# Performance work log

Measured on AMD Instinct MI355X. Metric: run time of the kernel, lower is better.

The kernel has to match this reference:

```python
"""One inference step of a hybrid diffusion / flow-matching backbone (context-as-prefix, adaLN).

Each of the DEPTH layers runs three token mixers in parallel on the same RMS-normalised,
adaLN-modulated input, all fed by ONE combined input projection:
  A) 2-D neighbourhood attention over the latent grid (8 heads x 64) with a learned per-head
     relative-position bias; latent queries additionally attend to ALL context keys in the same softmax.
  B) multi-scale pooling mixer (4 channel groups, centred mean windows 2/4/8/16, minus token).
  C) Conformer convolution module (GLU -> depthwise conv width 31 -> LayerNorm -> swish).
Each branch is projected to D_MODEL, merged with per-channel sigmoid gates (from the input), then one
output projection; gated residual; then a SwiGLU FFN sub-layer; one final RMSNorm.
Context tokens use c_ctx for modulation and only see context tokens; latent tokens use c.

Inputs:
  x_prompt (BATCH, SEQ, D_MODEL)        context tokens of new requests (group i)
  x_sample (DEC_BATCH, DEC_SEQ, D_MODEL) noisy latent tokens (group ii), grid width GRID_W
  cache_k, cache_v (DEC_BATCH, DEPTH, PAST_LEN, NA_HEADS, NA_HEAD_DIM) cached context keys / values
  c (DEC_BATCH, D_MODEL) conditioning vectors; c_ctx (D_MODEL,) learned context conditioning
  followed by the per-layer weights (stacked over DEPTH) and final_g.
Output tuple:
  (y_prompt (BATCH, SEQ, D_MODEL),
   y_sample (DEC_BATCH, DEC_SEQ, D_MODEL),
   new_k (BATCH, DEPTH, SEQ, NA_HEADS, NA_HEAD_DIM),
   new_v (BATCH, DEPTH, SEQ, NA_HEADS, NA_HEAD_DIM))
"""
import jax, jax.numpy as jnp
from jax import lax
import numpy as np

D_MODEL = 1024
BATCH = 16
SEQ = 256
DEPTH = 4
DEC_BATCH = 2
DEC_SEQ = 1024
PAST_LEN = 256

GRID_W = 64
NA_HEADS = 8
NA_HEAD_DIM = D_MODEL // 16
NA_WIDTH = NA_HEADS * NA_HEAD_DIM
NA_KH = 8
NA_KW = 16
POOL_WINDOWS = (2, 4, 8, 16)
POOL_GROUPS = 4
POOL_WIDTH = D_MODEL // 4
POOL_GROUP_DIM = POOL_WIDTH // POOL_GROUPS
CONV_WIDTH = D_MODEL // 4
CONV_K = 31
N_BRANCH = 3
N_IN = 3 * NA_WIDTH + POOL_WIDTH + 2 * CONV_WIDTH + N_BRANCH * D_MODEL
FFN_HIDDEN = ((8 * D_MODEL + 3 * 256 - 1) // (3 * 256)) * 256
N_MOD = 6
EPS = 1e-6
NEG_INF = -1e30


def _rmsnorm(x, g):
    xf = x.astype(jnp.float32)
    y = xf * lax.rsqrt(jnp.mean(xf * xf, axis=-1, keepdims=True) + EPS)
    return (y * g.astype(jnp.float32)).astype(x.dtype)


def _layernorm(x, g, b):
    xf = x.astype(jnp.float32)
    mu = jnp.mean(xf, axis=-1, keepdims=True)
    xc = xf - mu
    y = xc * lax.rsqrt(jnp.mean(xc * xc, axis=-1, keepdims=True) + EPS)
    return (y * g.astype(jnp.float32) + b.astype(jnp.float32)).astype(x.dtype)


def _modulation(cond, w_mod, b_mod):
    m = jax.nn.silu(cond) @ w_mod + b_mod
    return jnp.split(m[:, None, :], N_MOD, axis=-1)


def _split_in(u):
    B, L, _ = u.shape
    bounds = np.cumsum([NA_WIDTH, NA_WIDTH, NA_WIDTH, POOL_WIDTH, 2 * CONV_WIDTH]).tolist()
    q, k, v, p_in, c_in, g_in = jnp.split(u, bounds, axis=-1)
    shp = (B, L, NA_HEADS, NA_HEAD_DIM)
    return q.reshape(shp), k.reshape(shp), v.reshape(shp), p_in, c_in, g_in


def _context_attention(q, k, v):
    B, L, H, dh = q.shape
    s = jnp.einsum('bqhd,bkhd->bhqk', q, k).astype(jnp.float32) * (dh ** -0.5)
    p = jax.nn.softmax(s, axis=-1).astype(v.dtype)
    return jnp.einsum('bhqk,bkhd->bqhd', p, v).reshape(B, L, H * dh)


def _neighbourhood_attention(q, k, v, k_ctx, v_ctx, rpb):
    B, L, H, dh = q.shape
    rows = L // GRID_W
    kh = min(NA_KH, rows)
    r = jnp.arange(rows)
    row_start = jnp.clip(r - kh // 2, 0, rows - kh)
    row_idx = row_start[:, None] + jnp.arange(kh)[None, :]
    c = jnp.arange(GRID_W)
    col_start = jnp.clip(c - NA_KW // 2, 0, GRID_W - NA_KW)
    col_in = (c[None, :] >= col_start[:, None]) & (c[None, :] < col_start[:, None] + NA_KW)
    qg = q.reshape(B, rows, GRID_W, H, dh)
    kg = k.reshape(B, rows, GRID_W, H, dh)[:, row_idx]
    vg = v.reshape(B, rows, GRID_W, H, dh)[:, row_idx]
    scale = dh ** -0.5
    s_loc = jnp.einsum('brqhd,brjkhd->bhrqjk', qg, kg).astype(jnp.float32) * scale
    ri = (row_idx - r[:, None]) + NA_KH - 1
    ci = jnp.clip(c[None, :] - c[:, None], -(NA_KW - 1), NA_KW - 1) + NA_KW - 1
    bias = rpb[:, ri[:, None, :, None], ci[None, :, None, :]]
    s_loc = jnp.where(col_in[None, None, None, :, None, :],
                      s_loc + bias[None].astype(jnp.float32), NEG_INF)
    s_ctx = jnp.einsum('brqhd,bchd->bhrqc', qg, k_ctx).astype(jnp.float32) * scale
    n_loc = kh * GRID_W
    s = jnp.concatenate([s_loc.reshape(B, H, rows, GRID_W, n_loc), s_ctx], axis=-1)
    p = jax.nn.softmax(s, axis=-1)
    p_loc = p[..., :n_loc].reshape(B, H, rows, GRID_W, kh, GRID_W).astype(v.dtype)
    p_ctx = p[..., n_loc:].astype(v.dtype)
    o = (jnp.einsum('bhrqjk,brjkhd->brqhd', p_loc, vg)
         + jnp.einsum('bhrqc,bchd->brqhd', p_ctx, v_ctx))
    return o.reshape(B, L, H * dh)


def _pool_mixer(p_in, w_pool, pool_scale):
    B, L, C = p_in.shape
    pf = p_in.astype(jnp.float32)
    cs = jnp.concatenate([jnp.zeros((B, 1, C), jnp.float32), lax.cumsum(pf, axis=1)], axis=1)
    t = jnp.arange(L)
    outs = []
    for g, w in enumerate(POOL_WINDOWS):
        lo = jnp.clip(t - w // 2, 0, L)
        hi = jnp.clip(t - w // 2 + w, 0, L)
        seg = cs[:, :, g * POOL_GROUP_DIM:(g + 1) * POOL_GROUP_DIM]
        cnt = (hi - lo).astype(jnp.float32)[None, :, None]
        outs.append((seg[:, hi] - seg[:, lo]) / cnt)
    pooled = (jnp.concatenate(outs, axis=-1) - pf).astype(p_in.dtype)
    y = jnp.einsum('blgc,gcd->blgd', pooled.reshape(B, L, POOL_GROUPS, POOL_GROUP_DIM), w_pool)
    return y.reshape(B, L, POOL_WIDTH) * pool_scale


def _conv_mixer(c_in, w_dw, b_dw, conv_norm_g, conv_norm_b):
    a, g = jnp.split(c_in, 2, axis=-1)
    h = a * jax.nn.sigmoid(g)
    h = lax.conv_general_dilated(h, w_dw[:, None, :], window_strides=(1,),
                                 padding=[(CONV_K // 2, CONV_K // 2)],
                                 dimension_numbers=('NWC', 'WIO', 'NWC'),
                                 feature_group_count=CONV_WIDTH) + b_dw
    h = _layernorm(h, conv_norm_g, conv_norm_b)
    return jax.nn.silu(h)


def _layer(x, mod, k_ctx, v_ctx, norm1_g, norm2_g, w_in, b_gate, rpb, w_oa, w_pool, pool_scale,
           w_ob, w_dw, b_dw, conv_norm_g, conv_norm_b, w_oc, w_out, w_gu, w_down):
    shift1, scale1, gate1, shift2, scale2, gate2 = mod
    B, L, D = x.shape
    h = _rmsnorm(x, norm1_g) * (1 + scale1) + shift1
    u = h @ w_in
    q, k, v, p_in, c_in, g_in = _split_in(u)
    if k_ctx is None:
        y_a = _context_attention(q, k, v)
        kv_out = (k, v)
    else:
        y_a = _neighbourhood_attention(q, k, v, k_ctx, v_ctx, rpb)
        kv_out = None
    y_a = y_a @ w_oa
    y_b = _pool_mixer(p_in, w_pool, pool_scale) @ w_ob
    y_c = _conv_mixer(c_in, w_dw, b_dw, conv_norm_g, conv_norm_b) @ w_oc
    gates = jax.nn.sigmoid(g_in + b_gate).reshape(B, L, N_BRANCH, D)
    merged = gates[:, :, 0] * y_a + gates[:, :, 1] * y_b + gates[:, :, 2] * y_c
    x = x + gate1 * (merged @ w_out)
    h2 = _rmsnorm(x, norm2_g) * (1 + scale2) + shift2
    a, b = jnp.split(h2 @ w_gu, 2, axis=-1)
    x = x + gate2 * ((jax.nn.silu(a) * b) @ w_down)
    return x, kv_out


def setup_inputs(seed: int = 0) -> dict:
    key = jax.random.key(seed)
    ks = jax.random.split(key, 32)

    def nrm(k, shape, scale):
        return scale * jax.random.normal(k, shape, jnp.float32)

    D = D_MODEL
    kv_shape = (DEC_BATCH, DEPTH, PAST_LEN, NA_HEADS, NA_HEAD_DIM)
    return {
        "x_prompt": nrm(ks[0], (BATCH, SEQ, D), 1.0),
        "x_sample": nrm(ks[1], (DEC_BATCH, DEC_SEQ, D), 1.0),
        "cache_k": nrm(ks[2], kv_shape, 1.0),
        "cache_v": nrm(ks[3], kv_shape, 1.0),
        "c": nrm(ks[4], (DEC_BATCH, D), 1.0),
        "c_ctx": nrm(ks[5], (D,), 1.0),
        "w_mod": nrm(ks[6], (DEPTH, D, N_MOD * D), 0.5 * D ** -0.5),
        "b_mod": nrm(ks[7], (DEPTH, N_MOD * D), 0.02),
        "norm1_g": 1.0 + nrm(ks[8], (DEPTH, D), 0.05),
        "norm2_g": 1.0 + nrm(ks[9], (DEPTH, D), 0.05),
        "w_in": nrm(ks[10], (DEPTH, D, N_IN), D ** -0.5),
        "b_gate": nrm(ks[11], (DEPTH, N_BRANCH * D), 0.02),
        "rpb": nrm(ks[12], (DEPTH, NA_HEADS, 2 * NA_KH - 1, 2 * NA_KW - 1), 0.1),
        "w_oa": nrm(ks[13], (DEPTH, NA_WIDTH, D), NA_WIDTH ** -0.5),
        "w_pool": nrm(ks[14], (DEPTH, POOL_GROUPS, POOL_GROUP_DIM, POOL_GROUP_DIM), POOL_GROUP_DIM ** -0.5),
        "pool_scale": 1.0 + nrm(ks[15], (DEPTH, POOL_WIDTH), 0.05),
        "w_ob": nrm(ks[16], (DEPTH, POOL_WIDTH, D), POOL_WIDTH ** -0.5),
        "w_dw": nrm(ks[17], (DEPTH, CONV_K, CONV_WIDTH), CONV_K ** -0.5),
        "b_dw": nrm(ks[18], (DEPTH, CONV_WIDTH), 0.02),
        "conv_norm_g": 1.0 + nrm(ks[19], (DEPTH, CONV_WIDTH), 0.05),
        "conv_norm_b": nrm(ks[20], (DEPTH, CONV_WIDTH), 0.02),
        "w_oc": nrm(ks[21], (DEPTH, CONV_WIDTH, D), CONV_WIDTH ** -0.5),
        "w_out": nrm(ks[22], (DEPTH, D, D), D ** -0.5),
        "w_gu": nrm(ks[23], (DEPTH, D, 2 * FFN_HIDDEN), D ** -0.5),
        "w_down": nrm(ks[24], (DEPTH, FFN_HIDDEN, D), FFN_HIDDEN ** -0.5),
        "final_g": 1.0 + nrm(ks[25], (D,), 0.05),
    }


def reference(x_prompt, x_sample, cache_k, cache_v, c, c_ctx, w_mod, b_mod, norm1_g, norm2_g,
              w_in, b_gate, rpb, w_oa, w_pool, pool_scale, w_ob, w_dw, b_dw, conv_norm_g,
              conv_norm_b, w_oc, w_out, w_gu, w_down, final_g):
    xp = x_prompt
    xs = x_sample
    ks_out, vs_out = [], []
    for l in range(DEPTH):
        prm = dict(norm1_g=norm1_g[l], norm2_g=norm2_g[l], w_in=w_in[l], b_gate=b_gate[l],
                   rpb=rpb[l], w_oa=w_oa[l], w_pool=w_pool[l], pool_scale=pool_scale[l],
                   w_ob=w_ob[l], w_dw=w_dw[l], b_dw=b_dw[l], conv_norm_g=conv_norm_g[l],
                   conv_norm_b=conv_norm_b[l], w_oc=w_oc[l], w_out=w_out[l], w_gu=w_gu[l],
                   w_down=w_down[l])
        mod_ctx = _modulation(c_ctx[None, :], w_mod[l], b_mod[l])
        mod_lat = _modulation(c, w_mod[l], b_mod[l])
        xp, kv = _layer(xp, mod_ctx, None, None, **prm)
        xs, _ = _layer(xs, mod_lat, cache_k[:, l], cache_v[:, l], **prm)
        ks_out.append(kv[0])
        vs_out.append(kv[1])
    y_prompt = _rmsnorm(xp, final_g)
    y_sample = _rmsnorm(xs, final_g)
    new_k = jnp.stack(ks_out, axis=1)
    new_v = jnp.stack(vs_out, axis=1)
    return (y_prompt, y_sample, new_k, new_v)
```

## Files before the change

### kernel.hip

```cpp
#include <hip/hip_runtime.h>
#include <cstdio>
#include <cstdint>

#ifndef MK_PER_PHASE
#define MK_PER_PHASE 0
#endif

#ifndef MK_REPEAT
#define MK_REPEAT 0
#endif
#define MK_REPS(bit) ((MK_REPEAT >> (bit)) & 1 ? 2 : 1)
#ifndef MK_VAR
#define MK_VAR 0
#endif

constexpr int D = 1024, MP = 4096, MS = 2048, M = MP + MS, DEPTH = 4;
constexpr int NIN = 5376, FFN = 2816, NGU = 2 * FFN, NMOD = 6 * D;
constexpr int NAW = 512, PW = 256, CW = 256, CONVK = 31;
constexpr float EPS = 1e-6f;
constexpr float LOG2E = 1.4426950408889634f;
constexpr float QSCALE = 0.125f * LOG2E;

constexpr size_t MiB = 1u << 20;
constexpr size_t WS_CTL = 0, CTL_ZERO_BYTES = 5 * MiB / 4;
constexpr int CW_BAR = 4096;
constexpr int CF_MODRAW = 16384;
constexpr int CF_C1 = CF_MODRAW + DEPTH * 3 * NMOD;
constexpr int CF_C2 = CF_C1 + DEPTH * 3 * NIN;
constexpr int CF_RSS = CF_C2 + DEPTH * 3 * NGU;
constexpr int CF_END = CF_RSS + 9 * M;
static_assert((size_t)CF_END * 4 <= CTL_ZERO_BYTES, "control region");
constexpr size_t WS_MODT = 2 * MiB;
constexpr size_t WS_WIN = 4 * MiB;
constexpr size_t WS_WGU = 46 * MiB;
constexpr size_t WS_WDN = 90 * MiB;
constexpr size_t WS_WBR = 112 * MiB;
constexpr size_t WS_WOUT = 120 * MiB;
constexpr size_t WS_X = 128 * MiB;
constexpr size_t WS_XG = 152 * MiB;
constexpr size_t WS_Q = 164 * MiB, WS_K = 170 * MiB;
constexpr size_t WS_VT = 176 * MiB;
constexpr size_t WS_KC = 182 * MiB;
constexpr size_t WS_VTC = 184 * MiB;
constexpr size_t WS_PIN = 186 * MiB;
constexpr size_t WS_CIN = 189 * MiB;
constexpr size_t WS_G = 195 * MiB;
constexpr size_t WS_ABR = 231 * MiB;
constexpr size_t WS_MF = 243 * MiB;
constexpr size_t WS_MB = 267 * MiB;
constexpr size_t WS_ACT = 279 * MiB;
constexpr size_t WS_END = 312 * MiB;
constexpr size_t VT_SAMPLE_OFF = (size_t)16 * 8 * 64 * 256;

constexpr size_t OUT_Y = 0, OUT_K = (size_t)M * D, OUT_V = OUT_K + (size_t)16 * DEPTH * 256 * 512;

#define GAS __attribute__((address_space(1)))
#define LAS __attribute__((address_space(3)))
typedef unsigned short bf16_t;
typedef short bf16x8 __attribute__((ext_vector_type(8)));
typedef float f32x4 __attribute__((ext_vector_type(4)));
typedef float f32x2 __attribute__((ext_vector_type(2)));
typedef float f32x16 __attribute__((ext_vector_type(16)));
typedef unsigned u32x4 __attribute__((ext_vector_type(4)));
typedef unsigned u32x2 __attribute__((ext_vector_type(2)));
typedef __bf16 bf16x2_t __attribute__((ext_vector_type(2)));
#define LDS_WAIT() asm volatile("s_waitcnt lgkmcnt(0)" ::: "memory")

__device__ __forceinline__ unsigned pk2(float lo, float hi) { f32x2 v = {lo, hi}; bf16x2_t b = __builtin_convertvector(v, bf16x2_t); return __builtin_bit_cast(unsigned, b); }
__device__ __forceinline__ u32x4 pk8(f32x4 a, f32x4 b) { u32x4 w; w.x = pk2(a[0], a[1]); w.y = pk2(a[2], a[3]); w.z = pk2(b[0], b[1]); w.w = pk2(b[2], b[3]); return w; }
__device__ __forceinline__ float bf_lo(unsigned w) { return __uint_as_float(w << 16); }
__device__ __forceinline__ float bf_hi(unsigned w) { return __uint_as_float(w & 0xffff0000u); }
__device__ __forceinline__ float sigmoidf_(float x) { return __builtin_amdgcn_rcpf(1.0f + __builtin_amdgcn_exp2f(-LOG2E * x)); }
__device__ __forceinline__ float wave_sum(float v) {
#pragma unroll
    for (int o = 1; o < 64; o <<= 1) v += __shfl_xor(v, o);
    return v;
}
__device__ __forceinline__ int pos_of_key(int t) { return (t & ~12) | ((t & 4) << 1) | ((t & 8) >> 1); }
__device__ __forceinline__ int mod_row_of_pm(int pm) { return pm < 16 ? 0 : 1 + ((pm - 16) >> 2); }

namespace pg8 {
constexpr int BM = 256, BK = 64, HALF = 128, HTB = HALF * BK * 2  , STAGE_BYTES = 8 * HTB, NXCD = 8, WGM = 3;
__host__ __device__ __forceinline__ int lds_byte(int r, int c) { return r * 128 + ((((c >> 3) ^ (r >> 1)) & 7) << 4) + (c & 7) * 2; }
__host__ __device__ __forceinline__ void stage_rc(int b, int& R, int& C) { R = b >> 7; C = (((b >> 4) ^ (R >> 1)) & 7) * 8; }
__host__ __device__ __forceinline__ int perm32(int rho) { const int n = rho >> 4, i = rho & 15; return 8 * (i >> 2) + 4 * n + (i & 3); }

struct Unit { int pm, pn, k0, nt, kind, half; };
struct Gemm { const bf16_t* A; const bf16_t* Bt; int lda, ldb; };

struct TileOrder {
    int nM, nN, nwg, G, c, nt;
    __device__ void init(int M_, int N_, int K_, int G_, int c_) { nM = M_ / BM; nN = N_ / BM; nwg = nM * nN; G = G_; c = c_; nt = K_ / BK; }
    __device__ bool next(int i, Unit& u) const {
        const long L = (long)i * G + c; if (L >= nwg) return false;
        int wgid = (int)L; { const int q = nwg / NXCD, r = nwg % NXCD, xcd = wgid % NXCD, off = wgid / NXCD; wgid = (xcd < r ? xcd * (q + 1) : r * (q + 1) + (xcd - r) * q) + off; }
        const int nig = WGM * nN, gid = wgid / nig, fm = gid * WGM, gsz = (nM - fm) < WGM ? (nM - fm) : WGM;
        u.pm = fm + ((wgid % nig) % gsz); u.pn = (wgid % nig) / gsz; u.k0 = 0; u.nt = nt; u.kind = 0; u.half = 0; return true;
    }
};
struct TileOrderGU {
    int nM, nN, nwg, nw, c, nt;
    __device__ void init(int M_, int N_, int K_, int nw_, int c_) { nM = M_ / BM; nN = N_ / BM; nwg = nM * nN; nw = nw_; c = c_; nt = K_ / BK; }
    __device__ __forceinline__ void done(const Unit&, int) const {}
    __device__ void tile_of(int L, Unit& u) const {
        const int wgid = (L % NXCD) * (nwg / NXCD) + L / NXCD;
        const int nig = 3 * nN, gid = wgid / nig, fm = gid * 3;
        u.pm = fm + ((wgid % nig) % 3); u.pn = (wgid % nig) / 3; u.k0 = 0; u.nt = nt; u.kind = 0;
    }
    __device__ bool next(int i, Unit& u) const {
        if (c >= nw || i > 2) return false;
        if (i < 2) { tile_of(i * nw + c, u); u.half = 0; return true; }
        const int j = c >> 3, per = (nwg - 2 * nw) / NXCD;
        if (j >= 2 * per) return false;
        tile_of(2 * nw + (j >> 1) * NXCD + (c & 7), u); u.half = 1 + (j & 1); return true;
    }
};

struct PanelOrder {
    int c, nseg, ka, na, kb, nb, kc, nc;
    __device__ bool next(int i, Unit& u) const {
        if (c >= 96 || i >= nseg) return false;
        const int T = (c & 7) * 12 + (c >> 3);
        u.pm = T >> 2; u.pn = T & 3; u.k0 = i == 0 ? ka : (i == 1 ? kb : kc); u.nt = i == 0 ? na : (i == 1 ? nb : nc); u.kind = i; u.half = 0; return true;
    }
};

template <class Epi, class Sched>
__device__ __forceinline__ void gemm_phase(LAS unsigned char* lds, const Gemm g, const Sched& S, const Epi& E) {
    int tid = threadIdx.x; asm volatile("" : "+v"(tid));
    const int wid = __builtin_amdgcn_readfirstlane(tid >> 6), lane = tid & 63, wr = wid >> 2, wc = wid & 3, fr = lane & 15, fq = lane >> 4;
    unsigned voffA[2], voffB[2];
#pragma unroll
    for (int i = 0; i < 2; ++i) { int R, C; stage_rc(tid * 16 + i * 8192, R, C); const int Rb = (R & ~31) + perm32(R & 31);
        voffA[i] = (unsigned)(R * g.lda + C) * 2u; voffB[i] = (unsigned)(Rb * g.ldb + C) * 2u; }
    const size_t kstep = (size_t)(BK * 2);
    const size_t hstepA = (size_t)HALF * g.lda * 2, hstepB = (size_t)HALF * g.ldb * 2;
    const size_t tstepA = 2 * hstepA, tstepB = 2 * hstepB;
    const unsigned ldsw = (unsigned)wid * 1024u;
    const int aoffk[2] = {lds_byte(wr * 64 + fr, fq * 8), lds_byte(wr * 64 + fr, fq * 8 + 32)}, boffk[2] = {lds_byte(wc * 32 + fr, fq * 8), lds_byte(wc * 32 + fr, fq * 8 + 32)};
#define PG8_SA(b, h) (((b) * 2 + (h)) * HTB)
#define PG8_SB(b, h) ((4 + (b) * 2 + (h)) * HTB)
#define PG8_STAGE(bufoff, gbase, voff) do { _Pragma("unroll") for (int _i = 0; _i < 2; ++_i) \
        __builtin_amdgcn_global_load_lds((const unsigned*)((const char*)(gbase) + (voff)[_i]), (LAS unsigned*)(lds + (bufoff) + ldsw + _i * 8192), 16, 0, 0); } while (0)
#define PG8_LDA(dst, b, h) do { _Pragma("unroll") for (int m = 0; m < 4; ++m) _Pragma("unroll") for (int k = 0; k < 2; ++k) dst[m][k] = *(const LAS bf16x8*)(lds + PG8_SA(b, h) + aoffk[k] + m * 2048); } while (0)
#define PG8_LDB(dst, b, h) do { _Pragma("unroll") for (int n = 0; n < 2; ++n) _Pragma("unroll") for (int k = 0; k < 2; ++k) dst[n][k] = *(const LAS bf16x8*)(lds + PG8_SB(b, h) + boffk[k] + n * 2048); } while (0)
#define PG8_MMA(ai, bj, At, Bt) do { __builtin_amdgcn_s_setprio(1); _Pragma("unroll") for (int m = 0; m < 4; ++m) _Pragma("unroll") for (int n = 0; n < 2; ++n) _Pragma("unroll") for (int k = 0; k < 2; ++k) \
        acc[ai][bj][m][n] = __builtin_amdgcn_mfma_f32_16x16x32_bf16(Bt[n][k], At[m][k], acc[ai][bj][m][n], 0, 0, 0); __builtin_amdgcn_s_setprio(0); } while (0)
#define PG8_WAIT_V(n) asm volatile("s_waitcnt vmcnt(" #n ")" ::: "memory")
#define PG8_WAIT_L(n) asm volatile("s_waitcnt lgkmcnt(" #n ")" ::: "memory")
#define PG8_BAR __builtin_amdgcn_s_barrier()
#define PG8_SCHED __builtin_amdgcn_sched_barrier(0)
    Unit cur, nxt; int ui = 0;
    if (!S.next(0, cur)) return;
    f32x4 acc[2][2][4][2];
#pragma unroll
    for (int a = 0; a < 2; ++a)
#pragma unroll
        for (int b = 0; b < 2; ++b)
#pragma unroll
            for (int m = 0; m < 4; ++m)
#pragma unroll
                for (int n = 0; n < 2; ++n) acc[a][b][m][n] = (f32x4){0.f, 0.f, 0.f, 0.f};
    bf16x8 At[4][2], B0[2][2], B1[2][2];
    const char* cA = (const char*)g.A + (size_t)cur.pm * tstepA + (size_t)cur.k0 * 2; const char* cB = (const char*)g.Bt + (size_t)cur.pn * tstepB + (size_t)cur.k0 * 2;
    PG8_STAGE(PG8_SB(0, 0), cB, voffB); PG8_STAGE(PG8_SB(0, 1), cB + hstepB, voffB); PG8_STAGE(PG8_SA(0, 0), cA, voffA); PG8_STAGE(PG8_SA(0, 1), cA + hstepA, voffA);
    if (wr == 1) PG8_BAR;
    PG8_WAIT_V(2); PG8_BAR;
    PG8_STAGE(PG8_SB(1, 0), cB + kstep, voffB); PG8_STAGE(PG8_SA(1, 0), cA + kstep, voffA); PG8_STAGE(PG8_SB(1, 1), cB + hstepB + kstep, voffB);
    PG8_WAIT_V(6); PG8_BAR;
    for (;;) {
        const bool has_next = S.next(ui + 1, nxt);
        const char* nA = has_next ? (const char*)g.A + (size_t)nxt.pm * tstepA + (size_t)nxt.k0 * 2 : cA; const char* nB = has_next ? (const char*)g.Bt + (size_t)nxt.pn * tstepB + (size_t)nxt.k0 * 2 : cB;
        const int nt = cur.nt;
        const bool do0 = cur.half != 2, do1 = cur.half != 1;
        for (int t = 0; t < nt; t += 2) {
            const bool last = (t == nt - 2);
            const char* a1 = cA + (size_t)(t + 1) * kstep;
            const char* a2 = last ? nA : cA + (size_t)(t + 2) * kstep; const char* b2 = last ? nB : cB + (size_t)(t + 2) * kstep;
            const char* a3 = a2 + kstep; const char* b3 = b2 + kstep;
            PG8_LDB(B0, 0, 0); PG8_LDB(B1, 0, 1); PG8_SCHED; PG8_LDA(At, 0, 0); PG8_STAGE(PG8_SA(1, 1), a1 + hstepA, voffA);
            PG8_WAIT_V(8); PG8_WAIT_L(0); PG8_BAR; if (do0) { PG8_MMA(0, 0, At, B0); PG8_MMA(0, 1, At, B1); } PG8_BAR; PG8_SCHED;
            PG8_LDA(At, 0, 1); PG8_STAGE(PG8_SB(0, 0), b2, voffB); PG8_STAGE(PG8_SB(0, 1), b2 + hstepB, voffB); PG8_STAGE(PG8_SA(0, 0), a2, voffA);
            PG8_WAIT_V(8); PG8_WAIT_L(0); PG8_BAR; if (do1) { PG8_MMA(1, 0, At, B0); PG8_MMA(1, 1, At, B1); } PG8_BAR; PG8_SCHED;
            PG8_LDB(B0, 1, 0); PG8_LDB(B1, 1, 1); PG8_SCHED; PG8_LDA(At, 1, 0); PG8_STAGE(PG8_SA(0, 1), a2 + hstepA, voffA);
            PG8_WAIT_V(8); PG8_WAIT_L(0); PG8_BAR; if (do0) { PG8_MMA(0, 0, At, B0); PG8_MMA(0, 1, At, B1); } PG8_BAR; PG8_SCHED;
            PG8_LDA(At, 1, 1); PG8_STAGE(PG8_SB(1, 0), b3, voffB); PG8_STAGE(PG8_SB(1, 1), b3 + hstepB, voffB); PG8_STAGE(PG8_SA(1, 0), a3, voffA);
            PG8_WAIT_V(8); PG8_WAIT_L(0); PG8_BAR; if (do1) { PG8_MMA(1, 0, At, B0); PG8_MMA(1, 1, At, B1); } PG8_BAR; PG8_SCHED;
        }
        if (wr == 0) PG8_BAR;
        E(acc, cur, wr, wc, fr, fq);
        if (!has_next) break;
#pragma unroll
        for (int a = 0; a < 2; ++a)
#pragma unroll
            for (int b = 0; b < 2; ++b)
#pragma unroll
                for (int m = 0; m < 4; ++m)
#pragma unroll
                    for (int n = 0; n < 2; ++n) acc[a][b][m][n] = (f32x4){0.f, 0.f, 0.f, 0.f};
        cur = nxt; cA = nA; cB = nB; ++ui;
        if (wr == 1) PG8_BAR;
    }
    PG8_WAIT_V(0);
    PG8_BAR;
#undef PG8_SA
#undef PG8_SB
#undef PG8_STAGE
#undef PG8_LDA
#undef PG8_LDB
#undef PG8_MMA
#undef PG8_WAIT_V
#undef PG8_WAIT_L
#undef PG8_BAR
#undef PG8_SCHED
}
}

typedef f32x4 Acc[2][2][4][2];

struct EpiIn {
    const float* rss; const float* c1; const float* bgate;
    bf16_t *Q, *K, *Vt, *Pin, *Cin, *G; float *outk, *outv;
    __device__ __forceinline__ void operator()(const Acc& acc, const pg8::Unit& u, int wr, int wc, int fr, int fq) const {
        const int pn = u.pn, pm = u.pm, mr = mod_row_of_pm(pm);
        const int cb = pn * 256 + wc * 32 + 8 * fq;
        f32x4 cv[2][2];
#pragma unroll
        for (int bj = 0; bj < 2; ++bj)
#pragma unroll
            for (int n = 0; n < 2; ++n) { cv[bj][n] = *(const f32x4*)(c1 + (size_t)mr * NIN + cb + bj * 128 + 4 * n);
                if (pn >= 9) cv[bj][n] += *(const f32x4*)(bgate + (cb - 2304) + bj * 128 + 4 * n); }
        float rinvs[2][4];
#pragma unroll
        for (int ai = 0; ai < 2; ++ai)
#pragma unroll
            for (int m = 0; m < 4; ++m) rinvs[ai][m] = rss[pm * 256 + ai * 128 + wr * 64 + m * 16 + fr];
#pragma unroll
        for (int ai = 0; ai < 2; ++ai)
#pragma unroll
            for (int m = 0; m < 4; ++m) {
                const int row = pm * 256 + ai * 128 + wr * 64 + m * 16 + fr;
                const float rinv = 1.0f / sqrtf(rinvs[ai][m] * (1.0f / D) + EPS);
#pragma unroll
                for (int bj = 0; bj < 2; ++bj) {
                    const int col = cb + bj * 128;
                    f32x4 v0 = acc[ai][bj][m][0] * rinv + cv[bj][0], v1 = acc[ai][bj][m][1] * rinv + cv[bj][1];
                    if (pn < 2) {
                        *(u32x4*)(Q + (size_t)row * NAW + col) = pk8(v0 * QSCALE, v1 * QSCALE);
                    } else if (pn < 4) {
                        const int c = col - 512;
                        *(u32x4*)(K + (size_t)row * NAW + c) = pk8(v0, v1);
                        if (pm < 16) { float* o = outk + ((size_t)(pm * DEPTH * 256 + (row & 255))) * 512 + c; __builtin_nontemporal_store(v0, (f32x4*)o); __builtin_nontemporal_store(v1, (f32x4*)(o + 4)); }
                    } else if (pn < 6) {
                        const int c = col - 1024, h = c >> 6, d = c & 63;
                        if (pm < 16) { float* o = outv + ((size_t)(pm * DEPTH * 256 + (row & 255))) * 512 + c; __builtin_nontemporal_store(v0, (f32x4*)o); __builtin_nontemporal_store(v1, (f32x4*)(o + 4)); }
                        bf16_t* vb; int L;
                        if (pm < 16) { L = 256; vb = Vt + ((size_t)((pm * 8 + h) * 64 + d)) * 256 + pos_of_key(row & 255); }
                        else { const int rs = row - MP, bs = rs >> 10; L = 1024; vb = Vt + VT_SAMPLE_OFF + ((size_t)((bs * 8 + h) * 64 + d)) * 1024 + pos_of_key(rs & 1023); }
                        const u32x4 w = pk8(v0, v1);
                        vb[0] = (bf16_t)(w.x & 0xffff); vb[(size_t)L] = (bf16_t)(w.x >> 16); vb[(size_t)2 * L] = (bf16_t)(w.y & 0xffff); vb[(size_t)3 * L] = (bf16_t)(w.y >> 16);
                        vb[(size_t)4 * L] = (bf16_t)(w.z & 0xffff); vb[(size_t)5 * L] = (bf16_t)(w.z >> 16); vb[(size_t)6 * L] = (bf16_t)(w.w & 0xffff); vb[(size_t)7 * L] = (bf16_t)(w.w >> 16);
                    } else if (pn == 6) {
                        *(u32x4*)(Pin + (size_t)row * PW + (col - 1536)) = pk8(v0, v1);
                    } else if (pn < 9) {
                        *(u32x4*)(Cin + (size_t)row * 512 + (col - 1792)) = pk8(v0, v1);
                    } else {
#pragma unroll
                        for (int e = 0; e < 4; ++e) { v0[e] = sigmoidf_(v0[e]); v1[e] = sigmoidf_(v1[e]); }
                        *(u32x4*)(G + (size_t)row * 3072 + (col - 2304)) = pk8(v0, v1);
                    }
                }
                asm volatile("" ::: "memory");
            }
    }
};

struct EpiBranch {
    const bf16_t* G; float* mf; bf16_t* mb;
    __device__ __forceinline__ void operator()(const Acc& acc, const pg8::Unit& u, int wr, int wc, int fr, int fq) const {
        const int cb = u.pn * 256 + wc * 32 + 8 * fq, kind = u.kind;
#pragma unroll
        for (int ai = 0; ai < 2; ++ai)
#pragma unroll
            for (int m = 0; m < 4; ++m) {
                const int row = u.pm * 256 + ai * 128 + wr * 64 + m * 16 + fr;
#pragma unroll
                for (int bj = 0; bj < 2; ++bj) {
                    const int col = cb + bj * 128;
                    const u32x4 gw = *(const u32x4*)(G + (size_t)row * 3072 + kind * 1024 + col);
                    f32x4 v0 = acc[ai][bj][m][0], v1 = acc[ai][bj][m][1];
                    v0[0] *= bf_lo(gw.x); v0[1] *= bf_hi(gw.x); v0[2] *= bf_lo(gw.y); v0[3] *= bf_hi(gw.y);
                    v1[0] *= bf_lo(gw.z); v1[1] *= bf_hi(gw.z); v1[2] *= bf_lo(gw.w); v1[3] *= bf_hi(gw.w);
                    float* sp = mf + (size_t)row * D + col;
                    if (kind > 0) { v0 += *(const f32x4*)sp; v1 += *(const f32x4*)(sp + 4); }
                    if (kind < 2) { *(f32x4*)sp = v0; *(f32x4*)(sp + 4) = v1; }
                    else *(u32x4*)(mb + (size_t)row * D + col) = pk8(v0, v1);
                }
                asm volatile("" ::: "memory");
            }
    }
};

struct EpiRes {
    float* x; bf16_t* xg; const float* gate; const float* gsn; float* rssn;
    __device__ __forceinline__ void operator()(const Acc& acc, const pg8::Unit& u, int wr, int wc, int fr, int fq) const {
        const int mr = mod_row_of_pm(u.pm), cb = u.pn * 256 + wc * 32 + 8 * fq;
        float ss[2][4];
#pragma unroll
        for (int ai = 0; ai < 2; ++ai)
#pragma unroll
            for (int m = 0; m < 4; ++m) ss[ai][m] = 0.f;
#pragma unroll
        for (int bj = 0; bj < 2; ++bj) {
            const int col = cb + bj * 128;
            const f32x4 gt0 = *(const f32x4*)(gate + (size_t)mr * 6 * D + col), gt1 = *(const f32x4*)(gate + (size_t)mr * 6 * D + col + 4);
            const f32x4 gs0 = *(const f32x4*)(gsn + (size_t)mr * 6 * D + col), gs1 = *(const f32x4*)(gsn + (size_t)mr * 6 * D + col + 4);
#pragma unroll
            for (int ai = 0; ai < 2; ++ai)
#pragma unroll
                for (int m = 0; m < 4; ++m) {
                    const int row = u.pm * 256 + ai * 128 + wr * 64 + m * 16 + fr;
                    float* xp = x + (size_t)row * D + col;
                    f32x4 x0 = *(const f32x4*)xp, x1 = *(const f32x4*)(xp + 4);
                    x0 += gt0 * acc[ai][bj][m][0]; x1 += gt1 * acc[ai][bj][m][1];
                    *(f32x4*)xp = x0; *(f32x4*)(xp + 4) = x1;
                    ss[ai][m] += (x0[0] * x0[0] + x0[1] * x0[1]) + (x0[2] * x0[2] + x0[3] * x0[3]) + (x1[0] * x1[0] + x1[1] * x1[1]) + (x1[2] * x1[2] + x1[3] * x1[3]);
                    *(u32x4*)(xg + (size_t)row * D + col) = pk8(x0 * gs0, x1 * gs1);
                    asm volatile("" ::: "memory");
                }
        }
#pragma unroll
        for (int ai = 0; ai < 2; ++ai)
#pragma unroll
            for (int m = 0; m < 4; ++m) {
                float s = ss[ai][m];
                s += __shfl_xor(s, 16); s += __shfl_xor(s, 32);
                if (fq == 0) atomicAdd(rssn + u.pm * 256 + ai * 128 + wr * 64 + m * 16 + fr, s);
            }
    }
};

struct EpiGU {
    const float* rss; const float* c2; bf16_t* act;
    __device__ __forceinline__ void operator()(const Acc& acc, const pg8::Unit& u, int wr, int wc, int fr, int fq) const {
        const int mr = mod_row_of_pm(u.pm), ca0 = u.pn * 128 + wc * 32 + 8 * fq;
        f32x4 ca[2], cbv[2];
#pragma unroll
        for (int n = 0; n < 2; ++n) { ca[n] = *(const f32x4*)(c2 + (size_t)mr * NGU + ca0 + 4 * n); cbv[n] = *(const f32x4*)(c2 + (size_t)mr * NGU + FFN + ca0 + 4 * n); }
        float rinvs[2][4];
#pragma unroll
        for (int ai = 0; ai < 2; ++ai)
#pragma unroll
            for (int m = 0; m < 4; ++m) rinvs[ai][m] = rss[u.pm * 256 + ai * 128 + wr * 64 + m * 16 + fr];
#pragma unroll
        for (int ai = 0; ai < 2; ++ai)
#pragma unroll
            for (int m = 0; m < 4; ++m) {
                if (u.half == 2 - ai) continue;
                const int row = u.pm * 256 + ai * 128 + wr * 64 + m * 16 + fr;
                const float rinv = 1.0f / sqrtf(rinvs[ai][m] * (1.0f / D) + EPS);
                f32x4 o[2];
#pragma unroll
                for (int n = 0; n < 2; ++n) {
                    const f32x4 a = acc[ai][0][m][n] * rinv + ca[n], b = acc[ai][1][m][n] * rinv + cbv[n];
#pragma unroll
                    for (int e = 0; e < 4; ++e) o[n][e] = a[e] * sigmoidf_(a[e]) * b[e];
                }
                *(u32x4*)(act + (size_t)row * FFN + ca0) = pk8(o[0], o[1]);
                asm volatile("" ::: "memory");
            }
    }
};

namespace g192 {
constexpr int TM = 192, TN = 128, BK = 64, ABYTES = TM * BK * 2, BBYTES = TN * BK * 2, SBYTES = ABYTES + BBYTES;
typedef f32x4 Acc6[6][2];
template <class Epi>
__device__ __forceinline__ void gemm(LAS unsigned char* lds, const bf16_t* A, int lda, const bf16_t* Bt, int ldb, int pm, int pn, int nt, const Epi& E) {
    int tid = threadIdx.x; asm volatile("" : "+v"(tid));
    const int wid = __builtin_amdgcn_readfirstlane(tid >> 6), lane = tid & 63, wr = wid >> 2, wc = wid & 3, fr = lane & 15, fq = lane >> 4;
    unsigned voffA[3], voffB[2];
#pragma unroll
    for (int i = 0; i < 3; ++i) { int R, C; pg8::stage_rc((wid + 8 * i) * 1024 + lane * 16, R, C); voffA[i] = (unsigned)(R * lda + C) * 2u; }
#pragma unroll
    for (int i = 0; i < 2; ++i) { int R, C; pg8::stage_rc((wid + 8 * i) * 1024 + lane * 16, R, C); const int Rb = (R & ~31) + pg8::perm32(R & 31); voffB[i] = (unsigned)(Rb * ldb + C) * 2u; }
    const char* gA = (const char*)(A + (size_t)pm * TM * lda); const char* gB = (const char*)(Bt + (size_t)pn * TN * ldb);
    const unsigned ldsw = (unsigned)wid * 1024u;
    const int aoffk[2] = {pg8::lds_byte(wr * 96 + fr, fq * 8), pg8::lds_byte(wr * 96 + fr, fq * 8 + 32)}, boffk[2] = {ABYTES + pg8::lds_byte(wc * 32 + fr, fq * 8), ABYTES + pg8::lds_byte(wc * 32 + fr, fq * 8 + 32)};
#define G192_STAGE(slot, t) do { \
        _Pragma("unroll") for (int _i = 0; _i < 3; ++_i) __builtin_amdgcn_global_load_lds((const unsigned*)(gA + (size_t)(t) * (BK * 2) + voffA[_i]), (LAS unsigned*)(lds + (slot) * SBYTES + ldsw + _i * 8192), 16, 0, 0); \
        _Pragma("unroll") for (int _i = 0; _i < 2; ++_i) __builtin_amdgcn_global_load_lds((const unsigned*)(gB + (size_t)(t) * (BK * 2) + voffB[_i]), (LAS unsigned*)(lds + (slot) * SBYTES + ABYTES + ldsw + _i * 8192), 16, 0, 0); } while (0)
#define G192_WAIT_V(n) asm volatile("s_waitcnt vmcnt(" #n ")" ::: "memory")
#define G192_WAIT_L(n) asm volatile("s_waitcnt lgkmcnt(" #n ")" ::: "memory")
    f32x4 acc[6][2], tot[6][2];
#pragma unroll
    for (int m = 0; m < 6; ++m)
#pragma unroll
        for (int n = 0; n < 2; ++n) { acc[m][n] = (f32x4){0.f, 0.f, 0.f, 0.f}; tot[m][n] = (f32x4){0.f, 0.f, 0.f, 0.f}; }
    G192_STAGE(0, 0); G192_STAGE(1, 1); G192_STAGE(2, 2);
    G192_WAIT_V(10); __builtin_amdgcn_s_barrier();
#pragma unroll 1
    for (int t = 0; t < nt; ++t) {
        const int slot = t & 3;
        if (t + 3 < nt) G192_STAGE((t + 3) & 3, t + 3);
        bf16x8 At[6][2], Bf[2][2];
        const LAS unsigned char* sb = lds + slot * SBYTES;
#pragma unroll
        for (int n = 0; n < 2; ++n)
#pragma unroll
            for (int k = 0; k < 2; ++k) Bf[n][k] = *(const LAS bf16x8*)(sb + boffk[k] + n * 2048);
#pragma unroll
        for (int m = 0; m < 6; ++m)
#pragma unroll
            for (int k = 0; k < 2; ++k) At[m][k] = *(const LAS bf16x8*)(sb + aoffk[k] + m * 2048);
        G192_WAIT_L(0);
        __builtin_amdgcn_s_setprio(1);
#pragma unroll
        for (int m = 0; m < 6; ++m)
#pragma unroll
            for (int n = 0; n < 2; ++n)
#pragma unroll
                for (int k = 0; k < 2; ++k) acc[m][n] = __builtin_amdgcn_mfma_f32_16x16x32_bf16(Bf[n][k], At[m][k], acc[m][n], 0, 0, 0);
        __builtin_amdgcn_s_setprio(0);
        if (Epi::BRANCH) { if (t == 7 || t == 11 || t == nt - 1) E.seg(acc, tot, t == 7 ? 0 : (t == 11 ? 1 : 2), pm, pn, wr, wc, fr, fq); }
        if (t + 3 < nt) G192_WAIT_V(10); else if (t + 2 < nt) G192_WAIT_V(5); else G192_WAIT_V(0);
        __builtin_amdgcn_s_barrier();
    }
    E(Epi::BRANCH ? tot : acc, pm, pn, wr, wc, fr, fq);
#undef G192_STAGE
#undef G192_WAIT_V
#undef G192_WAIT_L
}
}

struct EpiBranch192 {
    static constexpr bool BRANCH = true;
    const bf16_t* G; bf16_t* mb;
    __device__ __forceinline__ void seg(g192::Acc6& acc, g192::Acc6& tot, int kind, int pm, int pn, int wr, int wc, int fr, int fq) const {
        const int col = pn * 128 + wc * 32 + 8 * fq;
#pragma unroll
        for (int m = 0; m < 6; ++m) {
            const int row = pm * 192 + wr * 96 + m * 16 + fr;
            const u32x4 gw = *(const u32x4*)(G + (size_t)row * 3072 + kind * 1024 + col);
            f32x4 g0 = {bf_lo(gw.x), bf_hi(gw.x), bf_lo(gw.y), bf_hi(gw.y)}, g1 = {bf_lo(gw.z), bf_hi(gw.z), bf_lo(gw.w), bf_hi(gw.w)};
            tot[m][0] += g0 * acc[m][0]; tot[m][1] += g1 * acc[m][1];
            acc[m][0] = (f32x4){0.f, 0.f, 0.f, 0.f}; acc[m][1] = (f32x4){0.f, 0.f, 0.f, 0.f};
        }
    }
    __device__ __forceinline__ void operator()(const g192::Acc6& tot, int pm, int pn, int wr, int wc, int fr, int fq) const {
        const int col = pn * 128 + wc * 32 + 8 * fq;
#pragma unroll
        for (int m = 0; m < 6; ++m) { const int row = pm * 192 + wr * 96 + m * 16 + fr; *(u32x4*)(mb + (size_t)row * D + col) = pk8(tot[m][0], tot[m][1]); }
    }
};
struct EpiRes192 {
    static constexpr bool BRANCH = false;
    float* x; bf16_t* xg; const float* gate; const float* gsn; float* rssn;
    __device__ __forceinline__ void seg(g192::Acc6&, g192::Acc6&, int, int, int, int, int, int, int) const {}
    __device__ __forceinline__ void operator()(const g192::Acc6& acc, int pm, int pn, int wr, int wc, int fr, int fq) const {
        const int col = pn * 128 + wc * 32 + 8 * fq;
        f32x4 xv[6][2], gt[6][2], gs[6][2];
#pragma unroll
        for (int m = 0; m < 6; ++m) {
            const int row = pm * 192 + wr * 96 + m * 16 + fr;
            const int mr = row < MP ? 0 : 1 + ((row - MP) >> 10);
            const float* gp = gate + (size_t)mr * 6 * D + col; const float* sp = gsn + (size_t)mr * 6 * D + col; const float* xp = x + (size_t)row * D + col;
            xv[m][0] = *(const f32x4*)xp; xv[m][1] = *(const f32x4*)(xp + 4);
            gt[m][0] = *(const f32x4*)gp; gt[m][1] = *(const f32x4*)(gp + 4); gs[m][0] = *(const f32x4*)sp; gs[m][1] = *(const f32x4*)(sp + 4);
        }
#pragma unroll
        for (int m = 0; m < 6; ++m) {
            const int row = pm * 192 + wr * 96 + m * 16 + fr;
            float* xp = x + (size_t)row * D + col;
            const f32x4 x0 = xv[m][0] + gt[m][0] * acc[m][0], x1 = xv[m][1] + gt[m][1] * acc[m][1];
            *(f32x4*)xp = x0; *(f32x4*)(xp + 4) = x1;
            float ss = (x0[0] * x0[0] + x0[1] * x0[1]) + (x0[2] * x0[2] + x0[3] * x0[3]) + (x1[0] * x1[0] + x1[1] * x1[1]) + (x1[2] * x1[2] + x1[3] * x1[3]);
            *(u32x4*)(xg + (size_t)row * D + col) = pk8(x0 * gs[m][0], x1 * gs[m][1]);
            ss += __shfl_xor(ss, 16); ss += __shfl_xor(ss, 32);
            if (fq == 0) atomicAdd(rssn + row, ss);
        }
    }
};

struct AttnState { f32x16 o0, o1; float m, l; };
struct KVFrag { bf16x8 k[4], v[2][2]; };
__device__ __forceinline__ void attn_load(KVFrag& f, const bf16_t* kptr  , const bf16_t* vptr  , int vstride32  ) {
#pragma unroll
    for (int s = 0; s < 4; ++s) f.k[s] = *(const bf16x8*)(kptr + 16 * s);
#pragma unroll
    for (int dt = 0; dt < 2; ++dt)
#pragma unroll
        for (int ks = 0; ks < 2; ++ks) f.v[dt][ks] = *(const bf16x8*)(vptr + (size_t)dt * vstride32 + 16 * ks);
}
__device__ __forceinline__ void attn_tile(AttnState& st, const bf16x8 (&qf)[4], const KVFrag& f, bool local, const LAS float* rl, int cq, int cs, int ck0  ) {
    f32x16 s = {0.f, 0.f, 0.f, 0.f, 0.f, 0.f, 0.f, 0.f, 0.f, 0.f, 0.f, 0.f, 0.f, 0.f, 0.f, 0.f};
#pragma unroll
    for (int k = 0; k < 4; ++k) s = __builtin_amdgcn_mfma_f32_32x32x16_bf16(f.k[k], qf[k], s, 0, 0, 0);
    if (local) {
        const LAS float* rb = rl + (ck0 - cq + 15);
        const int d0 = ck0 - cs;
#pragma unroll
        for (int i = 0; i < 16; ++i) {
            const int o = (i & 3) + 8 * (i >> 2);
            const bool ok = (unsigned)(d0 + o) < 16u;
            s[i] = ok ? s[i] + rb[o] : -1e30f;
        }
    }
    float mx = fmaxf(fmaxf(s[0], s[1]), fmaxf(s[2], s[3]));
#pragma unroll
    for (int i = 4; i < 16; i += 4) mx = fmaxf(mx, fmaxf(fmaxf(s[i], s[i + 1]), fmaxf(s[i + 2], s[i + 3])));
    mx = fmaxf(mx, __shfl_xor(mx, 32));
    const float mo = st.m, mn = fmaxf(mo, mx);
    st.m = mn;
    float ls = 0.f;
#pragma unroll
    for (int i = 0; i < 16; ++i) { const float p = __builtin_amdgcn_exp2f(s[i] - mn); s[i] = p; ls += p; }
    if (__builtin_amdgcn_ballot_w64(mn > mo) != 0ull) {
        const float alpha = __builtin_amdgcn_exp2f(mo - mn);
        st.l *= alpha;
#pragma unroll
        for (int i = 0; i < 16; ++i) { st.o0[i] *= alpha; st.o1[i] *= alpha; }
    }
    st.l += ls;
    u32x4 w0, w1;
    w0.x = pk2(s[0], s[1]); w0.y = pk2(s[2], s[3]); w0.z = pk2(s[4], s[5]); w0.w = pk2(s[6], s[7]);
    w1.x = pk2(s[8], s[9]); w1.y = pk2(s[10], s[11]); w1.z = pk2(s[12], s[13]); w1.w = pk2(s[14], s[15]);
    const bf16x8 p0 = __builtin_bit_cast(bf16x8, w0), p1 = __builtin_bit_cast(bf16x8, w1);
    st.o0 = __builtin_amdgcn_mfma_f32_32x32x16_bf16(f.v[0][0], p0, st.o0, 0, 0, 0);
    st.o0 = __builtin_amdgcn_mfma_f32_32x32x16_bf16(f.v[0][1], p1, st.o0, 0, 0, 0);
    st.o1 = __builtin_amdgcn_mfma_f32_32x32x16_bf16(f.v[1][0], p0, st.o1, 0, 0, 0);
    st.o1 = __builtin_amdgcn_mfma_f32_32x32x16_bf16(f.v[1][1], p1, st.o1, 0, 0, 0);
}
__device__ __forceinline__ void attn_store(const AttnState& st, bf16_t* orow  , int hf) {
    const float lt = st.l + __shfl_xor(st.l, 32);
    const float inv = 1.0f / lt;
#pragma unroll
    for (int g = 0; g < 4; ++g) {
        u32x2 a, b;
        a.x = pk2(st.o0[4 * g] * inv, st.o0[4 * g + 1] * inv); a.y = pk2(st.o0[4 * g + 2] * inv, st.o0[4 * g + 3] * inv);
        b.x = pk2(st.o1[4 * g] * inv, st.o1[4 * g + 1] * inv); b.y = pk2(st.o1[4 * g + 2] * inv, st.o1[4 * g + 3] * inv);
        *(u32x2*)(orow + 8 * g + 4 * hf) = a;
        *(u32x2*)(orow + 32 + 8 * g + 4 * hf) = b;
    }
}
struct AttnPtrs { const bf16_t *Q, *K, *Vt, *Kc, *Vtc; bf16_t* Abr; };
constexpr int PA_K_BYTES = 256 * 128, PA_V_BYTES = 64 * 512;
struct StageRegs { u32x4 kv[4], vv[4]; };
__device__ __forceinline__ void attn_stage_load(StageRegs& R, const bf16_t* ksrc, const bf16_t* vsrc, int vld, int nkeys, int tid) {
    const int nch = nkeys * 8, sh = nkeys == 256 ? 5 : 3;
#pragma unroll
    for (int i = 0; i < 4; ++i) { int q = tid + 512 * i; q = q < nch ? q : nch - 1;
        R.kv[i] = *(const u32x4*)(ksrc + (size_t)(q >> 3) * NAW + 8 * (q & 7));
        R.vv[i] = *(const u32x4*)(vsrc + (size_t)(q >> sh) * vld + 8 * (q & ((1 << sh) - 1))); }
}
__device__ __forceinline__ void attn_stage_store(const StageRegs& R, int nkeys, LAS unsigned char* kl, LAS unsigned char* vl, int tid) {
    const int nch = nkeys * 8, sh = nkeys == 256 ? 5 : 3;
#pragma unroll
    for (int i = 0; i < 4; ++i) { const int q = tid + 512 * i; if (q < nch) {
        const int key = q >> 3, c = q & 7, d = q >> sh, cv = q & ((1 << sh) - 1);
        *(LAS u32x4*)(kl + key * 128 + ((c ^ (key & 7)) << 4)) = R.kv[i];
        *(LAS u32x4*)(vl + d * 512 + ((cv ^ (d & 15)) << 4)) = R.vv[i]; } }
}
__device__ __forceinline__ void attn_lds_frag(KVFrag& f, const LAS unsigned char* kl, const LAS unsigned char* vl, int kt, int r32, int hf) {
    const int key = 32 * kt + r32;
#pragma unroll
    for (int s = 0; s < 4; ++s) f.k[s] = *(const LAS bf16x8*)(kl + key * 128 + (((2 * s + hf) ^ (key & 7)) << 4));
#pragma unroll
    for (int dt = 0; dt < 2; ++dt)
#pragma unroll
        for (int ks = 0; ks < 2; ++ks) { const int d = 32 * dt + r32; f.v[dt][ks] = *(const LAS bf16x8*)(vl + d * 512 + (((4 * kt + 2 * ks + hf) ^ (d & 15)) << 4)); }
}
__device__ __forceinline__ void attn_prompt_lds(const AttnPtrs& P, const LAS unsigned char* kl, const LAS unsigned char* vl, int bh, int qt, int lane) {
    const int r32 = lane & 31, hf = lane >> 5, b = bh >> 3, h = bh & 7;
    const int qrow = b * 256 + qt * 32 + r32;
    bf16x8 qf[4];
#pragma unroll
    for (int s = 0; s < 4; ++s) qf[s] = *(const bf16x8*)(P.Q + (size_t)qrow * NAW + h * 64 + 16 * s + 8 * hf);
    AttnState st; st.m = -1e30f; st.l = 0.f;
#pragma unroll
    for (int i = 0; i < 16; ++i) { st.o0[i] = 0.f; st.o1[i] = 0.f; }
    KVFrag fa, fb;
    attn_lds_frag(fa, kl, vl, 0, r32, hf);
#pragma unroll 1
    for (int t = 0; t < 8; t += 2) {
        attn_lds_frag(fb, kl, vl, t + 1, r32, hf);
        attn_tile(st, qf, fa, false, nullptr, 0, 0, 0);
        if (t + 2 < 8) attn_lds_frag(fa, kl, vl, t + 2, r32, hf);
        attn_tile(st, qf, fb, false, nullptr, 0, 0, 0);
    }
    attn_store(st, P.Abr + (size_t)qrow * D + h * 64, hf);
}
constexpr int ATT_PART_FLOATS = 34 * 64;
__device__ __forceinline__ void attn_sample_block(const AttnPtrs& P, LAS unsigned char* kl, LAS unsigned char* vl, const LAS float* rpl, LAS float* parts, int blk, int wave, int lane) {
    const int r32 = lane & 31, hf = lane >> 5, tid = wave * 64 + lane;
    const int bs = blk >> 6, h = (blk >> 3) & 7, i2 = (blk & 7) * 2;
    const int u = wave >> 1, half = wave & 1, r = i2 + (u >> 1), qh = u & 1;
    const int qrow = MP + bs * 1024 + r * 64 + qh * 32 + r32;
    const int cq = qh * 32 + r32; int cs = cq - 8; cs = cs < 0 ? 0 : (cs > 48 ? 48 : cs);
    int rs = r - 4; rs = rs < 0 ? 0 : (rs > 8 ? 8 : rs);
    int rs0 = i2 - 4; rs0 = rs0 < 0 ? 0 : (rs0 > 8 ? 8 : rs0);
    int rs1 = i2 - 3; rs1 = rs1 < 0 ? 0 : (rs1 > 8 ? 8 : rs1);
    const int nstage = rs1 != rs0 ? 4 : 3;
    const bf16_t* kloc = P.K + (size_t)(MP + bs * 1024) * NAW + h * 64;
    const bf16_t* vloc = P.Vt + VT_SAMPLE_OFF + (size_t)((bs * 8 + h) * 64) * 1024;
    bf16x8 qf[4];
#pragma unroll
    for (int s = 0; s < 4; ++s) qf[s] = *(const bf16x8*)(P.Q + (size_t)qrow * NAW + h * 64 + 16 * s + 8 * hf);
    AttnState st; st.m = -1e30f; st.l = 0.f;
#pragma unroll
    for (int i = 0; i < 16; ++i) { st.o0[i] = 0.f; st.o1[i] = 0.f; }
    LAS float* part = parts + u * ATT_PART_FLOATS;
    StageRegs R;
    attn_stage_load(R, P.Kc + (size_t)(bs * 256) * NAW + h * 64, P.Vtc + (size_t)((bs * 8 + h) * 64) * 256, 256, 256, tid);
#pragma unroll 1
    for (int sg = 0; sg < nstage; ++sg) {
        if (sg) __syncthreads();
        const int row0 = rs0 + 4 * (sg - 1);
        attn_stage_store(R, sg == 3 ? 64 : 256, kl, vl, tid);
        { const int sn = sg + 1 < nstage ? sg + 1 : 1, rown = rs0 + 4 * (sn - 1);
          attn_stage_load(R, kloc + (size_t)(rown * 64) * NAW, vloc + rown * 64, 1024, sn == 3 ? 64 : 256, tid); }
        LDS_WAIT(); __syncthreads();
        KVFrag f;
        if (sg == 0) {
#pragma unroll 1
            for (int kt = 4 * half; kt < 4 * half + 4; ++kt) { attn_lds_frag(f, kl, vl, kt, r32, hf); attn_tile(st, qf, f, false, nullptr, 0, 0, 0); }
        } else {
            const int nt = sg == 3 ? 2 : 8;
#pragma unroll 1
            for (int kt = half * (nt >> 1); kt < (half + 1) * (nt >> 1); ++kt) {
                const int jr = row0 + (kt >> 1), ch = kt & 1;
                if (jr < rs || jr >= rs + 8) continue;
                attn_lds_frag(f, kl, vl, kt, r32, hf);
                attn_tile(st, qf, f, true, rpl + (h * 15 + (jr - r + 7)) * 31, cq, cs, ch * 32 + 4 * hf);
            }
        }
    }
    if (half == 1) {
#pragma unroll
        for (int i = 0; i < 16; ++i) { part[i * 64 + lane] = st.o0[i]; part[(16 + i) * 64 + lane] = st.o1[i]; }
        part[32 * 64 + lane] = st.m; part[33 * 64 + lane] = st.l;
    }
    LDS_WAIT(); __syncthreads();
    if (half == 0) {
        const float m1 = part[32 * 64 + lane], l1 = part[33 * 64 + lane];
        const float mn = fmaxf(st.m, m1), a0 = __builtin_amdgcn_exp2f(st.m - mn), a1 = __builtin_amdgcn_exp2f(m1 - mn);
        st.l = st.l * a0 + l1 * a1;
#pragma unroll
        for (int i = 0; i < 16; ++i) { st.o0[i] = st.o0[i] * a0 + part[i * 64 + lane] * a1; st.o1[i] = st.o1[i] * a0 + part[(16 + i) * 64 + lane] * a1; }
        attn_store(st, P.Abr + (size_t)qrow * D + h * 64, hf);
    }
}

struct PcPtrs { const bf16_t *Pin, *Cin; const float *wdw, *bdw, *cng, *cnb; bf16_t* Abr; };
__device__ __forceinline__ f32x4 ld_bf4(const bf16_t* p) { const u32x2 w = *(const u32x2*)p; return (f32x4){bf_lo(w.x), bf_hi(w.x), bf_lo(w.y), bf_hi(w.y)}; }
__device__ __forceinline__ f32x4 up_bf4(u32x2 w) { return (f32x4){bf_lo(w.x), bf_hi(w.x), bf_lo(w.y), bf_hi(w.y)}; }
__device__ __forceinline__ void pool_unit(const PcPtrs& P, int unit, int lane) {
    const int row0 = unit * 8;
    const int L = row0 < MP ? 256 : 1024;
    const int sb = row0 < MP ? (row0 & ~255) : MP + ((row0 - MP) & ~1023);
    const int hw = 1 << (lane >> 4);
    const int t0 = row0 - sb;
    u32x2 pv[24];
#pragma unroll
    for (int i = 0; i < 24; ++i) { int t = t0 - 8 + i; t = t < 0 ? 0 : (t > L - 1 ? L - 1 : t); pv[i] = *(const u32x2*)(P.Pin + (size_t)(sb + t) * PW + 4 * lane); }
#pragma unroll
    for (int tt = 0; tt < 8; ++tt) {
        f32x4 sum = {0.f, 0.f, 0.f, 0.f}; float cnt = 0.f;
#pragma unroll
        for (int o = -8; o < 8; ++o) {
            const int t = t0 + tt + o;
            const bool in = (o >= -hw) && (o < hw) && (t >= 0) && (t < L);
            const f32x4 v = up_bf4(pv[tt + o + 8]);
            sum += in ? v : (f32x4){0.f, 0.f, 0.f, 0.f}; cnt += in ? 1.f : 0.f;
        }
        const f32x4 r = sum * __builtin_amdgcn_rcpf(cnt) - up_bf4(pv[tt + 8]);
        u32x2 w; w.x = pk2(r[0], r[1]); w.y = pk2(r[2], r[3]);
        *(u32x2*)(P.Abr + (size_t)(row0 + tt) * D + 512 + 4 * lane) = w;
    }
}
__device__ __forceinline__ void conv_unit(const PcPtrs& P, const LAS float* wl, int unit, int lane) {
    constexpr int T = 8;
    const int row0 = unit * T;
    const int L = row0 < MP ? 256 : 1024;
    const int sb = row0 < MP ? (row0 & ~255) : MP + ((row0 - MP) & ~1023);
    const int t0 = row0 - sb;
    f32x4 acc[T];
    const f32x4 bias = *(const f32x4*)(P.bdw + 4 * lane);
#pragma unroll
    for (int tt = 0; tt < T; ++tt) acc[tt] = bias;
#pragma unroll 1
    for (int c = 0; c < 2; ++c) {
        u32x2 ar[20], gr[20];
#pragma unroll
        for (int i = 0; i < 20; ++i) {
            const int t = t0 - 15 + 20 * c + i;
            const bool ok = (t >= 0) && (t < L);
            const bf16_t* p = P.Cin + (size_t)(sb + (ok ? t : 0)) * 512 + 4 * lane;
            ar[i] = *(const u32x2*)p; gr[i] = *(const u32x2*)(p + 256);
            if (!ok) { ar[i] = (u32x2){0u, 0u}; }
        }
#pragma unroll
        for (int g4 = 0; g4 < 5; ++g4) {
            const int s0 = 20 * c + 4 * g4;
            f32x4 tp[11];
#pragma unroll
            for (int q = 0; q < 11; ++q) tp[q] = *(const LAS f32x4*)(wl + (s0 + q) * CW + 4 * lane);
#pragma unroll
            for (int i = 0; i < 4; ++i) {
                const f32x4 a = up_bf4(ar[4 * g4 + i]), g = up_bf4(gr[4 * g4 + i]);
                f32x4 hh;
#pragma unroll
                for (int e = 0; e < 4; ++e) hh[e] = a[e] * sigmoidf_(g[e]);
#pragma unroll
                for (int tt = 0; tt < T; ++tt) acc[tt] += hh * tp[i - tt + 7];
            }
            asm volatile("" ::: "memory");
        }
    }
    const f32x4 lg = *(const f32x4*)(P.cng + 4 * lane), lb = *(const f32x4*)(P.cnb + 4 * lane);
    float s1[T], s2[T];
#pragma unroll
    for (int tt = 0; tt < T; ++tt) s1[tt] = (acc[tt][0] + acc[tt][1]) + (acc[tt][2] + acc[tt][3]);
#pragma unroll
    for (int o = 1; o < 64; o <<= 1)
#pragma unroll
        for (int tt = 0; tt < T; ++tt) s1[tt] += __shfl_xor(s1[tt], o);
#pragma unroll
    for (int tt = 0; tt < T; ++tt) { const float mu = s1[tt] * (1.0f / CW); acc[tt] = acc[tt] - mu; s2[tt] = (acc[tt][0] * acc[tt][0] + acc[tt][1] * acc[tt][1]) + (acc[tt][2] * acc[tt][2] + acc[tt][3] * acc[tt][3]); }
#pragma unroll
    for (int o = 1; o < 64; o <<= 1)
#pragma unroll
        for (int tt = 0; tt < T; ++tt) s2[tt] += __shfl_xor(s2[tt], o);
#pragma unroll
    for (int tt = 0; tt < T; ++tt) {
        const float rstd = 1.0f / sqrtf(s2[tt] * (1.0f / CW) + EPS);
        f32x4 y = acc[tt] * rstd * lg + lb;
#pragma unroll
        for (int e = 0; e < 4; ++e) y[e] = y[e] * sigmoidf_(y[e]);
        u32x2 o; o.x = pk2(y[0], y[1]); o.y = pk2(y[2], y[3]);
        *(u32x2*)(P.Abr + (size_t)(row0 + tt) * D + 768 + 4 * lane) = o;
    }
}

#define XB_TMO      128
#define XB_XCNT(j)  (256  + 64 * (j))
#define XB_XSUB(j)  (1280 + 64 * (j))
#define XB_XGEN(j)  (2304 + 64 * (j))
#define XB_TOP      3328
#define XB_TOPGEN   3392
#define XB_LCNT(j)  (3456 + 64 * (j))
#define XB_MISMATCH 4480
#define XB_CONV     4544
#define XCD_BAR_WORDS 4608
#define XB_SPIN_CAP (1u << 18)
__device__ __forceinline__ unsigned xb_ld(unsigned* p)              { return __hip_atomic_load(p, __ATOMIC_RELAXED, __HIP_MEMORY_SCOPE_AGENT); }
__device__ __forceinline__ unsigned xb_add(unsigned* p, unsigned v) { return __hip_atomic_fetch_add(p, v, __ATOMIC_RELAXED, __HIP_MEMORY_SCOPE_AGENT); }
__device__ __forceinline__ unsigned xb_poll_rmw(unsigned* p) { unsigned r, z = 0u; asm volatile("global_atomic_add %0, %1, %2, off sc0\n\ts_waitcnt vmcnt(0)" : "=v"(r) : "v"(p), "v"(z) : "memory"); return r; }
__device__ __forceinline__ unsigned xb_xcc_id() { return (unsigned)__builtin_amdgcn_s_getreg((3 << 11) | 20) & 0xFu; }
#define XB_SPIN(cond, bar) do { unsigned _sp = 0; while (cond) { __builtin_amdgcn_s_sleep(1); \
    if ((++_sp & 255u) == 0u) { if (xb_ld(&(bar)[XB_TMO])) break; if (_sp > XB_SPIN_CAP) { atomicAdd(&(bar)[XB_TMO], 1u); break; } } } } while (0)
struct XcdBarrier { unsigned* bar; unsigned x; unsigned nloc, nx; };
#define XB_LOCAL_OK 0x80000000u
__device__ __forceinline__ XcdBarrier xcd_barrier_post(unsigned* bar) {
    XcdBarrier b; b.bar = bar; b.x = xb_xcc_id(); b.nloc = 0u; b.nx = 0u;
    asm volatile("" : "+s"(b.x));
    if (threadIdx.x == 0) {
        if (b.x != (blockIdx.x & 7u) || gridDim.x != 256u) { (void)xb_add(&bar[XB_MISMATCH], 1u); asm volatile("s_waitcnt vmcnt(0)" ::: "memory"); }
        (void)xb_add(&bar[XB_XCNT(b.x)], 1u);
    }
    return b;
}
__device__ __forceinline__ void xcd_barrier_complete(unsigned* bar, unsigned x, unsigned& nloc, unsigned& nx) {
    asm volatile("" : "+s"(bar));
    const unsigned G = gridDim.x * gridDim.y * gridDim.z;
    unsigned sum, cnt, mine, sp = 0u;
    for (;;) {
        sum = 0u; cnt = 0u; mine = 0u;
#pragma unroll
        for (unsigned j = 0; j < 16; ++j) { const unsigned c = xb_ld(&bar[XB_XCNT(j)]); sum += c; cnt += (c > 0u) ? 1u : 0u; mine = (j == x) ? c : mine; }
        if (sum == G) break;
        __builtin_amdgcn_s_sleep(1);
        if ((++sp & 255u) == 0u) { if (xb_ld(&bar[XB_TMO])) break; if (sp > XB_SPIN_CAP) { atomicAdd(&bar[XB_TMO], 1u); break; } }
    }
    nloc = mine > 0u ? mine : 1u; nx = cnt > 0u ? cnt : 1u;
}
__device__ __forceinline__ void xcd_barrier_t0(XcdBarrier& b) {
    {
        unsigned* bar = b.bar; asm volatile("" : "+s"(bar));
        unsigned bx_ = b.x; asm volatile("" : "+s"(bx_));
        __builtin_amdgcn_s_waitcnt(0);
        unsigned nloc = b.nloc, nx = b.nx;
        if (nloc == 0u) { xcd_barrier_complete(bar, bx_, nloc, nx); b.nloc = nloc; b.nx = nx | ((nloc == 32u && xb_ld(&bar[XB_MISMATCH]) == 0u) ? XB_LOCAL_OK : 0u); }
        nx &= ~XB_LOCAL_OK;
        const unsigned old = xb_add(&bar[XB_XSUB(bx_)], 1u);
        const unsigned gen = old / nloc;
        if (old + 1u == (gen + 1u) * nloc) {
            __builtin_amdgcn_fence(__ATOMIC_RELEASE, "agent");
            asm volatile("s_waitcnt vmcnt(0)" ::: "memory");
            const unsigned og = xb_add(&bar[XB_TOP], 1u);
            const unsigned tg = og / nx;
            if (og + 1u == (tg + 1u) * nx) xb_add(&bar[XB_TOPGEN], 1u);
            else XB_SPIN(xb_ld(&bar[XB_TOPGEN]) == tg, bar);
            __builtin_amdgcn_fence(__ATOMIC_ACQUIRE, "agent");
            xb_add(&bar[XB_XGEN(bx_)], 1u);
            asm volatile("s_waitcnt vmcnt(0)" ::: "memory");
        } else {
            XB_SPIN(xb_ld(&bar[XB_XGEN(bx_)]) == gen, bar);
            __builtin_amdgcn_fence(__ATOMIC_ACQUIRE, "agent");
            asm volatile("s_waitcnt vmcnt(0)" ::: "memory");
        }
    }
}
__device__ __forceinline__ void xcd_barrier(XcdBarrier& b) {
    asm volatile("s_waitcnt vmcnt(0)" ::: "memory");
    __syncthreads();
    if (threadIdx.x == 0) xcd_barrier_t0(b);
    b.nloc = __builtin_amdgcn_readfirstlane(b.nloc); b.nx = __builtin_amdgcn_readfirstlane(b.nx);
    __syncthreads();
}
__device__ __forceinline__ void xcd_local_barrier(XcdBarrier& b, unsigned k  , unsigned conv_need = 0u  ) {
    asm volatile("s_waitcnt vmcnt(0)" ::: "memory");
    __syncthreads();
    if (threadIdx.x == 0) {
        if (b.nx & XB_LOCAL_OK) {
            __builtin_amdgcn_s_waitcnt(0);
            unsigned* lb = b.bar; asm volatile("" : "+s"(lb));
            unsigned lx = b.x; asm volatile("" : "+s"(lx));
            unsigned* c = &lb[XB_LCNT(lx)];
            const unsigned target = k * 32u;
            (void)xb_add(c, 1u);
            XB_SPIN(xb_poll_rmw(c) < target, lb);
            if (conv_need) XB_SPIN(xb_ld(&lb[XB_CONV]) < conv_need, lb);
            __builtin_amdgcn_fence(__ATOMIC_ACQUIRE, "agent");
            asm volatile("s_waitcnt vmcnt(0)" ::: "memory");
        } else xcd_barrier_t0(b);
    }
    b.nloc = __builtin_amdgcn_readfirstlane(b.nloc); b.nx = __builtin_amdgcn_readfirstlane(b.nx);
    __syncthreads();
}

constexpr int TP_PITCH = 65, TP_BYTES = 64 * TP_PITCH * 4;
__device__ __forceinline__ void st16_wt(void* p, u32x4 v) { asm volatile("global_store_dwordx4 %0, %1, off sc1\n\ts_nop 1" :: "v"(p), "v"(v) : "memory"); }
template <bool WITH_C, bool GU_PERM, bool WT = false>
__device__ __forceinline__ void transpose_item(const float* W, int N, bf16_t* WTp, int ldt, int kcol0, LAS float* scr, int item, int lane,
                                               const float* shraw  , const float* shb  , float* csum  ) {
    const int nblk = N / 64, kb = item / nblk, nb = item % nblk, k0 = 64 * kb, n0 = 64 * nb;
    {
        const int r4 = lane >> 4, c4 = lane & 15;
        f32x4 v[16];
#pragma unroll
        for (int i = 0; i < 16; ++i) v[i] = __builtin_nontemporal_load((const f32x4*)(W + (size_t)(k0 + 4 * i + r4) * N + n0 + 4 * c4));
#pragma unroll
        for (int i = 0; i < 16; ++i) { LAS float* p = scr + (4 * i + r4) * TP_PITCH + 4 * c4; p[0] = v[i][0]; p[1] = v[i][1]; p[2] = v[i][2]; p[3] = v[i][3]; }
    }
    const int c = lane & 7, nn = lane >> 3;
    f32x4 sh[3][2];
    if (WITH_C) {
#pragma unroll
        for (int r = 0; r < 3; ++r)
#pragma unroll
            for (int h = 0; h < 2; ++h) sh[r][h] = *(const f32x4*)(shraw + (size_t)r * NMOD + k0 + 8 * c + 4 * h) + *(const f32x4*)(shb + k0 + 8 * c + 4 * h);
    }
    LDS_WAIT(); asm volatile("" ::: "memory");
#pragma unroll
    for (int j = 0; j < 8; ++j) {
        const int n = 8 * j + nn; const LAS float* s = scr + (8 * c) * TP_PITCH + n;
        float w[8];
#pragma unroll
        for (int q = 0; q < 8; ++q) w[q] = s[q * TP_PITCH];
        u32x4 o; o.x = pk2(w[0], w[1]); o.y = pk2(w[2], w[3]); o.z = pk2(w[4], w[5]); o.w = pk2(w[6], w[7]);
        int nrow = n0 + n;
        if (GU_PERM) nrow = nrow < FFN ? ((nrow >> 7) * 256 + (nrow & 127)) : (((nrow - FFN) >> 7) * 256 + 128 + ((nrow - FFN) & 127));
        if (WT) st16_wt(WTp + (size_t)nrow * ldt + kcol0 + k0 + 8 * c, o); else *(u32x4*)(WTp + (size_t)nrow * ldt + kcol0 + k0 + 8 * c) = o;
        if (WITH_C) {
            float d0 = 0.f, d1 = 0.f, d2 = 0.f;
#pragma unroll
            for (int q = 0; q < 8; ++q) { d0 += sh[0][q >> 2][q & 3] * w[q]; d1 += sh[1][q >> 2][q & 3] * w[q]; d2 += sh[2][q >> 2][q & 3] * w[q]; }
#pragma unroll
            for (int x = 1; x < 8; x <<= 1) { d0 += __shfl_xor(d0, x); d1 += __shfl_xor(d1, x); d2 += __shfl_xor(d2, x); }
            if (c == 0) { atomicAdd(csum + n0 + n, d0); atomicAdd(csum + N + n0 + n, d1); atomicAdd(csum + 2 * N + n0 + n, d2); }
        }
    }
    LDS_WAIT(); asm volatile("" ::: "memory");
}

constexpr int NWAVES = 8;
constexpr int I_IN = 16 * (NIN / 64), I_GU = 16 * (NGU / 64), I_DN = (FFN / 64) * 16, I_OUT = 16 * 16, I_OA = 8 * 16, I_OC = 4 * 16;
constexpr int I_LAYER = I_IN + I_GU + I_DN + I_OUT + I_OA + I_OC;
#ifndef MK_TAIL
#define MK_TAIL I_LAYER
#endif
constexpr int I_TAIL = MK_TAIL, I_HEAD = I_LAYER - I_TAIL;
constexpr int I_MIX = (I_TAIL >= 512) ? 384 : 0;
#ifndef MK_BG1
#define MK_BG1 1536
#endif
constexpr int I_BG1 = MK_BG1;
static_assert(I_HEAD + I_BG1 <= I_LAYER - I_MIX, "background split");
static_assert(I_HEAD == 0 && I_IN <= I_BG1, "every w_in item of the next layer belongs to the 24 converter workgroups (their tickets gate the XCD-local seam before the next in-projection)");
#define TRANSPOSE_LAYER_ITEM(l_, r0_, scr_, lane_) do { const int tl_ = (l_); int tr_ = (r0_); \
        const float* shraw1_ = MODRAW + (size_t)(tl_ * 3) * NMOD; const float* shraw2_ = MODRAW + (size_t)(tl_ * 3) * NMOD + 3 * D; \
        if (tr_ < I_IN) { transpose_item<true, false, true>(w_in + (size_t)tl_ * D * NIN, NIN, WIN + (size_t)tl_ * NIN * D, D, 0, scr_, tr_, lane_, shraw1_, b_mod + (size_t)tl_ * NMOD, C1 + (size_t)(tl_ * 3) * NIN); break; } tr_ -= I_IN; \
        if (tr_ < I_GU) { transpose_item<true, true>(w_gu + (size_t)tl_ * D * NGU, NGU, WGU + (size_t)tl_ * NGU * D, D, 0, scr_, tr_, lane_, shraw2_, b_mod + (size_t)tl_ * NMOD + 3 * D, C2 + (size_t)(tl_ * 3) * NGU); break; } tr_ -= I_GU; \
        if (tr_ < I_DN) { transpose_item<false, false>(w_down + (size_t)tl_ * FFN * D, D, WDN + (size_t)tl_ * D * FFN, FFN, 0, scr_, tr_, lane_, nullptr, nullptr, nullptr); break; } tr_ -= I_DN; \
        if (tr_ < I_OUT) { transpose_item<false, false>(w_out + (size_t)tl_ * D * D, D, WOUT + (size_t)tl_ * D * D, D, 0, scr_, tr_, lane_, nullptr, nullptr, nullptr); break; } tr_ -= I_OUT; \
        if (tr_ < I_OA) { transpose_item<false, false>(w_oa + (size_t)tl_ * NAW * D, D, WBR + (size_t)tl_ * D * D, D, 0, scr_, tr_, lane_, nullptr, nullptr, nullptr); break; } tr_ -= I_OA; \
        transpose_item<false, false>(w_oc + (size_t)tl_ * CW * D, D, WBR + (size_t)tl_ * D * D, D, 768, scr_, tr_, lane_, nullptr, nullptr, nullptr); } while (0)
constexpr int LDS_BYTES = 163840;
static_assert(8 * TP_BYTES <= LDS_BYTES, "LDS map");
constexpr int NPHASE = 2 + 6 * DEPTH + 1;

struct Args {
    const float* in[26]; float* out; unsigned char* ws; int ph_lo, ph_hi;
};

__global__ void __launch_bounds__(NWAVES * 64, 2) fwd_kernel(Args args) {
    extern __shared__ __attribute__((aligned(16))) unsigned char lds_raw[];
    LAS unsigned char* lds = (LAS unsigned char*)lds_raw;
    const int tid = threadIdx.x, lane = tid & 63, wave = __builtin_amdgcn_readfirstlane(tid >> 6);
    const int G = gridDim.x, bx = blockIdx.x;
    const int vcu = (G % 8 == 0) ? (bx % 8) * (G / 8) + bx / 8 : bx;
    const int gw = vcu * NWAVES + wave, NGW = G * NWAVES;
    typedef const Args __attribute__((address_space(4))) * ArgsP;
    ArgsP KAP = (ArgsP)__builtin_amdgcn_kernarg_segment_ptr();
#define PHASE_PTRS() asm volatile("" : "+s"(KAP))
#define WSB (KAP->ws)
#define ctlf ((float*)(WSB + WS_CTL))
#define x_prompt (KAP->in[0])
#define x_sample (KAP->in[1])
#define cache_k (KAP->in[2])
#define cache_v (KAP->in[3])
#define cvec (KAP->in[4])
#define c_ctx (KAP->in[5])
#define w_mod (KAP->in[6])
#define b_mod (KAP->in[7])
#define norm1_g (KAP->in[8])
#define norm2_g (KAP->in[9])
#define w_in (KAP->in[10])
#define b_gate (KAP->in[11])
#define rpb (KAP->in[12])
#define w_oa (KAP->in[13])
#define w_pool (KAP->in[14])
#define pool_scale (KAP->in[15])
#define w_ob (KAP->in[16])
#define w_dw (KAP->in[17])
#define b_dw (KAP->in[18])
#define conv_norm_g (KAP->in[19])
#define conv_norm_b (KAP->in[20])
#define w_oc (KAP->in[21])
#define w_out (KAP->in[22])
#define w_gu (KAP->in[23])
#define w_down (KAP->in[24])
#define final_g (KAP->in[25])
#define MODRAW (ctlf + CF_MODRAW)
#define C1 (ctlf + CF_C1)
#define C2 (ctlf + CF_C2)
#define RSS (ctlf + CF_RSS)
#define MODT ((float*)(WSB + WS_MODT))
#define WIN ((bf16_t*)(WSB + WS_WIN))
#define WGU ((bf16_t*)(WSB + WS_WGU))
#define WDN ((bf16_t*)(WSB + WS_WDN))
#define WBR ((bf16_t*)(WSB + WS_WBR))
#define WOUT ((bf16_t*)(WSB + WS_WOUT))
#define X ((float*)(WSB + WS_X))
#define XG ((bf16_t*)(WSB + WS_XG))
#define Qb ((bf16_t*)(WSB + WS_Q))
#define Kb ((bf16_t*)(WSB + WS_K))
#define VT ((bf16_t*)(WSB + WS_VT))
#define KC ((bf16_t*)(WSB + WS_KC))
#define VTC ((bf16_t*)(WSB + WS_VTC))
#define PIN ((bf16_t*)(WSB + WS_PIN))
#define CIN ((bf16_t*)(WSB + WS_CIN))
#define GT ((bf16_t*)(WSB + WS_G))
#define ABR ((bf16_t*)(WSB + WS_ABR))
#define MF ((float*)(WSB + WS_MF))
#define MB ((bf16_t*)(WSB + WS_MB))
#define ACT ((bf16_t*)(WSB + WS_ACT))

#if !MK_PER_PHASE
    XcdBarrier bar = xcd_barrier_post((unsigned*)(args.ws + WS_CTL) + CW_BAR);
#define GRID_BAR() xcd_barrier(bar)
#define LOCAL_BAR(k, cn) xcd_local_barrier(bar, (unsigned)(k), (unsigned)(cn))
#else
#define GRID_BAR() do {} while (0)
#define LOCAL_BAR(k, cn) do {} while (0)
#endif
    const int lo = args.ph_lo, hi = args.ph_hi;
#define IN(k) (lo <= (k) && (k) < hi)
#define SEAM(k) do { if (IN(k) && IN((k) + 1)) GRID_BAR(); } while (0)
#define SEAML(k, n, cn) do { if (IN(k) && IN((k) + 1)) LOCAL_BAR(n, cn); } while (0)

    for (int rep_ = 0; rep_ < MK_REPS(4); ++rep_) { if (rep_) GRID_BAR();
    float* MODRAW_W = rep_ ? MF : MODRAW; float* C1_W = rep_ ? MF + DEPTH * 3 * NMOD : C1; float* C2_W = rep_ ? MF + DEPTH * 3 * (NMOD + NIN) : C2;
    if (IN(0)) { PHASE_PTRS();
        LAS float* sil = (LAS float*)lds; LAS float* red = (LAS float*)(lds + 16384);
        for (int i = tid; i < 3 * D; i += NWAVES * 64) { const float s = i < D ? c_ctx[i] : cvec[i - D]; sil[i] = s * sigmoidf_(s); }
        __syncthreads();
        for (int it = vcu; it < DEPTH * 24 * 8; it += G) {
            const int l = it / 192, rem = it % 192, nc = rem >> 3, kq = rem & 7, k0 = kq * 128 + wave * 16, n0 = nc * 256 + 4 * lane;
            const float* wp = w_mod + ((size_t)l * D + k0) * NMOD + n0;
            f32x4 w[16];
#pragma unroll
            for (int kk = 0; kk < 16; ++kk) w[kk] = __builtin_nontemporal_load((const f32x4*)(wp + (size_t)kk * NMOD));
            f32x4 a0 = {0.f, 0.f, 0.f, 0.f}, a1 = a0, a2 = a0;
#pragma unroll
            for (int kk = 0; kk < 16; ++kk) { a0 += sil[k0 + kk] * w[kk]; a1 += sil[D + k0 + kk] * w[kk]; a2 += sil[2 * D + k0 + kk] * w[kk]; }
#pragma unroll
            for (int e = 0; e < 4; ++e) { red[(wave * 12 + e) * 64 + lane] = a0[e]; red[(wave * 12 + 4 + e) * 64 + lane] = a1[e]; red[(wave * 12 + 8 + e) * 64 + lane] = a2[e]; }
            __syncthreads();
            for (int o = tid; o < 12 * 64; o += NWAVES * 64) {
                float s = 0.f;
#pragma unroll
                for (int ww = 0; ww < 8; ++ww) s += red[ww * 768 + o];
                const int q = o >> 6, ln = o & 63, r = q >> 2, e = q & 3;
                atomicAdd(MODRAW_W + (size_t)(l * 3 + r) * NMOD + nc * 256 + 4 * ln + e, s);
            }
            __syncthreads();
        }
    }
    SEAM(0);

    if (IN(1)) { PHASE_PTRS();
        LAS float* scr = (LAS float*)(lds + wave * TP_BYTES);
        constexpr int I_T = I_LAYER + (DEPTH - 1) * I_HEAD;
        constexpr int I_OB = DEPTH * 16 * 4 * 8;
        constexpr int I_X = M;
        constexpr int I_KC = DEPTH * 2 * 256;
        constexpr int I_VC = DEPTH * 2 * 8 * 4;
        constexpr int I_MT = DEPTH * 3 * 6 * 4;
        constexpr int I_ALL = I_T + I_OB + I_X + I_KC + I_VC + I_MT;
        for (int it0 = gw; it0 < I_ALL; it0 += NGW) {
            int it = it0;
            if (it < I_T) {
                if (it < I_LAYER) TRANSPOSE_LAYER_ITEM(0, it, scr, lane);
                else if constexpr (I_HEAD > 0) { const int q = it - I_LAYER; TRANSPOSE_LAYER_ITEM(1 + q / I_HEAD, q % I_HEAD, scr, lane); }
                continue;
            }
            it -= I_T;
            if (it < I_OB) {
                const int l = it / 512, rem = it % 512, nch = rem >> 5, g = (rem >> 3) & 3, cc = rem & 7, n = nch * 64 + lane;
                float a[8];
#pragma unroll
                for (int c = 0; c < 8; ++c) a[c] = 0.f;
                const float* wp = w_pool + ((size_t)(l * 4 + g) * 64 + cc * 8) * 64;
                for (int d = 0; d < 64; ++d) {
                    const float wb = w_ob[((size_t)l * PW + g * 64 + d) * D + n] * pool_scale[l * PW + g * 64 + d];
#pragma unroll
                    for (int c = 0; c < 8; ++c) a[c] += wp[c * 64 + d] * wb;
                }
                u32x4 o; o.x = pk2(a[0], a[1]); o.y = pk2(a[2], a[3]); o.z = pk2(a[4], a[5]); o.w = pk2(a[6], a[7]);
                *(u32x4*)(WBR + ((size_t)l * D + n) * D + 512 + g * 64 + cc * 8) = o;
                continue;
            }
            it -= I_OB;
            if (it < I_X) {
                const int row = it, mr = row < MP ? 0 : 1 + ((row - MP) >> 10);
                const float* xr = row < MP ? x_prompt + (size_t)row * D : x_sample + (size_t)(row - MP) * D;
                float ss = 0.f;
#pragma unroll
                for (int j = 0; j < 4; ++j) {
                    const int col = 256 * j + 4 * lane;
                    const f32x4 v = *(const f32x4*)(xr + col);
                    *(f32x4*)(X + (size_t)row * D + col) = v;
                    ss += (v[0] * v[0] + v[1] * v[1]) + (v[2] * v[2] + v[3] * v[3]);
                    const f32x4 sc = *(const f32x4*)(MODRAW + (size_t)mr * NMOD + D + col) + *(const f32x4*)(b_mod + D + col);
                    const f32x4 gg = *(const f32x4*)(norm1_g + col) * (sc + 1.0f);
                    const f32x4 xs = v * gg;
                    u32x2 o; o.x = pk2(xs[0], xs[1]); o.y = pk2(xs[2], xs[3]);
                    *(u32x2*)(XG + (size_t)row * D + col) = o;
                }
                ss = wave_sum(ss);
                if (lane == 0) RSS[row] = ss;
                continue;
            }
            it -= I_X;
            if (it < I_KC) {
                const int l = it / 512, bs = (it >> 8) & 1, key = it & 255;
                const float* src = cache_k + (((size_t)(bs * DEPTH + l) * 256 + key) * 512) + 8 * lane;
                const f32x4 a = *(const f32x4*)src, b = *(const f32x4*)(src + 4);
                *(u32x4*)(KC + (((size_t)(l * 2 + bs) * 256 + key) * 512) + 8 * lane) = pk8(a, b);
                continue;
            }
            it -= I_KC;
            if (it < I_VC) {
                const int l = it / 64, bs = (it >> 5) & 1, h = (it >> 2) & 7, kb = it & 3, key = kb * 64 + lane;
                const float* src = cache_v + (((size_t)(bs * DEPTH + l) * 256 + key) * 512) + h * 64;
                bf16_t* dst = VTC + ((size_t)((l * 2 + bs) * 8 + h) * 64) * 256 + pos_of_key(key);
#pragma unroll
                for (int d4 = 0; d4 < 16; ++d4) {
                    const f32x4 v = *(const f32x4*)(src + 4 * d4);
                    const unsigned w0 = pk2(v[0], v[1]), w1 = pk2(v[2], v[3]);
                    dst[(size_t)(4 * d4 + 0) * 256] = (bf16_t)(w0 & 0xffff); dst[(size_t)(4 * d4 + 1) * 256] = (bf16_t)(w0 >> 16);
                    dst[(size_t)(4 * d4 + 2) * 256] = (bf16_t)(w1 & 0xffff); dst[(size_t)(4 * d4 + 3) * 256] = (bf16_t)(w1 >> 16);
                }
                continue;
            }
            it -= I_VC;
            {
                const int q = it & 3, which = (it >> 2) % 6, lr = it / 24, l = lr / 3, col = q * 256 + 4 * lane;
                const float* mraw = MODRAW + (size_t)lr * NMOD; const float* bm = b_mod + (size_t)l * NMOD;
                f32x4 v;
                if (which == 0) v = *(const f32x4*)(norm1_g + (size_t)l * D + col) * (*(const f32x4*)(mraw + D + col) + *(const f32x4*)(bm + D + col) + 1.0f);
                else if (which == 1) v = *(const f32x4*)(mraw + col) + *(const f32x4*)(bm + col);
                else if (which == 2) v = *(const f32x4*)(mraw + 2 * D + col) + *(const f32x4*)(bm + 2 * D + col);
                else if (which == 3) v = *(const f32x4*)(norm2_g + (size_t)l * D + col) * (*(const f32x4*)(mraw + 4 * D + col) + *(const f32x4*)(bm + 4 * D + col) + 1.0f);
                else if (which == 4) v = *(const f32x4*)(mraw + 3 * D + col) + *(const f32x4*)(bm + 3 * D + col);
                else v = *(const f32x4*)(mraw + 5 * D + col) + *(const f32x4*)(bm + 5 * D + col);
                *(f32x4*)(MODT + ((size_t)lr * 6 + which) * D + col) = v;
            }
        }
        LDS_WAIT(); __syncthreads();
    }
    }
    SEAM(1);

    for (int l = 0; l < DEPTH; ++l) {
        const int p0 = 2 + 6 * l;
        const float* modt_l = MODT + (size_t)l * 3 * 6 * D;
        for (int rep_ = 0; rep_ < MK_REPS(0); ++rep_) { if (rep_) GRID_BAR();
        if (IN(p0)) { PHASE_PTRS();
            pg8::Gemm g{XG, WIN + (size_t)l * NIN * D, D, D};
            pg8::TileOrder S; S.init(M, NIN, D, G, bx);
            EpiIn E{RSS + (size_t)(2 * l) * M, C1 + (size_t)(l * 3) * NIN, b_gate + (size_t)l * 3072, Qb, Kb, VT, PIN, CIN, GT,
                    args.out + OUT_K + (size_t)l * 256 * 512, args.out + OUT_V + (size_t)l * 256 * 512};
            pg8::gemm_phase<EpiIn, pg8::TileOrder>(lds, g, S, E);
        }
        }
        SEAM(p0);
        for (int rep_ = 0; rep_ < MK_REPS(1); ++rep_) { if (rep_) GRID_BAR();
        if (IN(p0 + 1)) { PHASE_PTRS();
            AttnPtrs AP{Qb, Kb, VT, KC + (size_t)l * 2 * 256 * 512, VTC + (size_t)l * 2 * 8 * 64 * 256, ABR};
            PcPtrs PP{PIN, CIN, w_dw + (size_t)l * CONVK * CW, b_dw + (size_t)l * CW, conv_norm_g + (size_t)l * CW, conv_norm_b + (size_t)l * CW, ABR};
            int lane_p = lane; asm volatile("" : "+v"(lane_p));
            if (vcu < 128) {
                LAS float* rpl = (LAS float*)(lds + 1024); LAS float* parts = (LAS float*)(lds + 16384);
                LAS unsigned char* kl = lds + 53248; LAS unsigned char* vl = kl + PA_K_BYTES;
                const float* rpb_l = rpb + (size_t)l * 8 * 15 * 31;
                for (int i = wave * 64 + lane_p; i < 8 * 15 * 31; i += NWAVES * 64) rpl[i] = rpb_l[i] * LOG2E;
                if (!(rep_ && MK_VAR == 1)) attn_sample_block(AP, kl, vl, rpl, parts, vcu, wave, lane_p);
                { const int pu = vcu * NWAVES + wave; if (pu < 768 && !(rep_ && (MK_VAR == 4 || MK_VAR == 5))) pool_unit(PP, pu, lane_p); }
            } else {
                LAS float* wl = (LAS float*)lds; LAS unsigned char* kl = lds + 49152; LAS unsigned char* vl = kl + PA_K_BYTES;
                const int bh = vcu - 128;
                for (int i = wave * 64 + lane_p; i < 47 * CW / 4; i += NWAVES * 64) { const int j = i / (CW / 4) - 7;
                    *(LAS f32x4*)(wl + 4 * i) = (j >= 0 && j < CONVK) ? *(const f32x4*)(PP.wdw + 4 * (i - 7 * (CW / 4))) : (f32x4){0.f, 0.f, 0.f, 0.f}; }
                { StageRegs R; attn_stage_load(R, AP.K + (size_t)((bh >> 3) * 256) * NAW + (bh & 7) * 64, AP.Vt + (size_t)(bh * 64) * 256, 256, 256, wave * 64 + lane_p); attn_stage_store(R, 256, kl, vl, wave * 64 + lane_p); }
                LDS_WAIT(); __syncthreads();
                if (!(rep_ && (MK_VAR == 2 || MK_VAR == 5))) attn_prompt_lds(AP, kl, vl, bh, wave, lane_p);
                { const int it = bh * NWAVES + wave;
                    if (it < 768) { if (!(rep_ && (MK_VAR == 3 || MK_VAR == 5))) conv_unit(PP, wl, it, lane_p); } }
                if (I_MIX > 0 && bh >= 96 && l + 1 < DEPTH && !rep_) {
                    __syncthreads();
                    LAS float* scr = (LAS float*)(lds + wave * TP_BYTES);
#pragma unroll 1
                    for (int r = I_LAYER - I_MIX + (bh - 96) * NWAVES + wave; r < I_LAYER; r += 32 * NWAVES) TRANSPOSE_LAYER_ITEM(l + 1, r, scr, lane_p);
                    LDS_WAIT();
                }
            }
            __syncthreads();
        }
        }
        SEAM(p0 + 1);
        const int t192 = (bx & 7) * 32 + (bx >> 3), pm192 = t192 >> 3, pn192 = t192 & 7;
        const bool has192 = (G == 256);
        for (int rep_ = 0; rep_ < MK_REPS(2); ++rep_) { if (rep_) GRID_BAR();
        if (IN(p0 + 2)) { PHASE_PTRS();
            EpiBranch192 E{GT, MB};
            if (has192) g192::gemm<EpiBranch192>(lds, ABR, D, WBR + (size_t)l * D * D, D, pm192, pn192, 16, E);
        }
        }
        SEAML(p0 + 2, 4 * l + 1, 0);
        for (int rep_ = 0; rep_ < MK_REPS(5); ++rep_) { if (rep_) GRID_BAR();
        if (IN(p0 + 3)) { PHASE_PTRS();
            EpiRes192 E{rep_ ? MF : X, rep_ ? ACT : XG, modt_l + 2 * D, modt_l + 3 * D, rep_ ? (float*)ABR : RSS + (size_t)(2 * l + 1) * M};
            if (has192) g192::gemm<EpiRes192>(lds, MB, D, WOUT + (size_t)l * D * D, D, pm192, pn192, 16, E);
        }
        }
        SEAML(p0 + 3, 4 * l + 2, 0);
        for (int rep_ = 0; rep_ < MK_REPS(3); ++rep_) { if (rep_) GRID_BAR();
        if (IN(p0 + 4)) { PHASE_PTRS();
            pg8::Gemm g{XG, WGU + (size_t)l * NGU * D, D, D};
            const bool bg = (I_TAIL > 0 && l + 1 < DEPTH && G == 256);
            const int nw = bg ? 232 : 256;
            pg8::TileOrderGU S; S.init(M, NGU, D, nw, bx);
            EpiGU E{RSS + (size_t)(2 * l + 1) * M, C2 + (size_t)(l * 3) * NGU, ACT};
            pg8::gemm_phase<EpiGU, pg8::TileOrderGU>(lds, g, S, E);
            if (bg && bx >= 128) {
                int lane_b = lane; asm volatile("" : "+v"(lane_b));
                LAS float* scr = (LAS float*)(lds + wave * TP_BYTES);
                const bool conv_only = bx >= nw;
                const int r0 = conv_only ? I_HEAD + (bx - 232) * NWAVES + wave : I_HEAD + I_BG1 + (bx - 128) * NWAVES + wave;
                const int r1 = conv_only ? I_HEAD + I_BG1 : I_LAYER - I_MIX, rs = conv_only ? 24 * NWAVES : 104 * NWAVES;
#pragma unroll 1
                for (int r = r0; r < r1; r += rs) TRANSPOSE_LAYER_ITEM(l + 1, r, scr, lane_b);
                LDS_WAIT(); asm volatile("s_waitcnt vmcnt(0)" ::: "memory"); __syncthreads();
                if (conv_only && tid == 0) (void)xb_add((unsigned*)(WSB + WS_CTL) + CW_BAR + XB_CONV, 1u);
            }
        }
        }
        SEAML(p0 + 4, 4 * l + 3, 0);
        for (int rep_ = 0; rep_ < MK_REPS(6); ++rep_) { if (rep_) GRID_BAR();
        if (IN(p0 + 5)) { PHASE_PTRS();
            EpiRes192 E{rep_ ? MF : X, rep_ ? MB : XG, modt_l + 5 * D, MODT + (size_t)((l + 1) % DEPTH) * 3 * 6 * D, rep_ ? (float*)ABR : RSS + (size_t)(2 * l + 2) * M};
            if (has192) g192::gemm<EpiRes192>(lds, ACT, FFN, WDN + (size_t)l * D * FFN, FFN, pm192, pn192, FFN / 64, E);
        }
        }
        SEAML(p0 + 5, 4 * l + 4, (l + 1 < DEPTH) ? 24 * (l + 1) : 0);
    }
    if (IN(NPHASE - 1)) { PHASE_PTRS();
        for (int row0 = (bx >> 3) * NWAVES + wave; row0 < M / 8; row0 += (G >> 3) * NWAVES) {
            const int row = (bx & 7) * (M / 8) + row0;
            const float rinv = 1.0f / sqrtf(RSS[(size_t)8 * M + row] * (1.0f / D) + EPS);
#pragma unroll
            for (int j = 0; j < 4; ++j) {
                const int col = 256 * j + 4 * lane;
                const f32x4 v = *(const f32x4*)(X + (size_t)row * D + col) * rinv * *(const f32x4*)(final_g + col);
                __builtin_nontemporal_store(v, (f32x4*)(args.out + OUT_Y + (size_t)row * D + col));
            }
        }
    }
#undef IN
#undef PHASE_PTRS
#undef WSB
#undef ctlf
#undef x_prompt
#undef x_sample
#undef cache_k
#undef cache_v
#undef cvec
#undef c_ctx
#undef w_mod
#undef b_mod
#undef norm1_g
#undef norm2_g
#undef w_in
#undef b_gate
#undef rpb
#undef w_oa
#undef w_pool
#undef pool_scale
#undef w_ob
#undef w_dw
#undef b_dw
#undef conv_norm_g
#undef conv_norm_b
#undef w_oc
#undef w_out
#undef w_gu
#undef w_down
#undef final_g
#undef MODRAW
#undef C1
#undef C2
#undef RSS
#undef MODT
#undef WIN
#undef WGU
#undef WDN
#undef WBR
#undef WOUT
#undef X
#undef XG
#undef Qb
#undef Kb
#undef VT
#undef KC
#undef VTC
#undef PIN
#undef CIN
#undef GT
#undef ABR
#undef MF
#undef MB
#undef ACT
#undef SEAM
#undef SEAML
}

extern "C" void kernel_launch(void* const* d_in, const int* in_sizes, int n_in, void* d_out, int out_size, void* d_ws, size_t ws_size, hipStream_t stream) {
    static int grid = 0;
    if (grid == 0) {
        if (n_in != 26 || ws_size < WS_END) { fprintf(stderr, "kernel_launch: expected 26 inputs and >= %zu bytes of workspace; got %d, %zu\n", (size_t)WS_END, n_in, ws_size); grid = -1; return; }
        int dev = 0, cus = 0;
        if (hipGetDevice(&dev) != hipSuccess || hipDeviceGetAttribute(&cus, hipDeviceAttributeMultiprocessorCount, dev) != hipSuccess) { grid = -1; return; }
        if (hipFuncSetAttribute((const void*)fwd_kernel, hipFuncAttributeMaxDynamicSharedMemorySize, LDS_BYTES) != hipSuccess) { fprintf(stderr, "kernel_launch: hipFuncSetAttribute failed\n"); grid = -1; return; }
        (void)hipGetLastError();
        grid = cus;
    }
    if (grid < 0) return;
    (void)hipMemsetAsync((char*)d_ws + WS_CTL, 0, CTL_ZERO_BYTES, stream);
    Args a{};
    for (int i = 0; i < 26; ++i) a.in[i] = (const float*)d_in[i];
    a.out = (float*)d_out; a.ws = (unsigned char*)d_ws;
#if MK_PER_PHASE
    for (int p = 0; p < NPHASE; ++p) { a.ph_lo = p; a.ph_hi = p + 1; hipLaunchKernelGGL(fwd_kernel, dim3(grid), dim3(NWAVES * 64), LDS_BYTES, stream, a); }
#else
    a.ph_lo = 0; a.ph_hi = NPHASE;
    hipLaunchKernelGGL(fwd_kernel, dim3(grid), dim3(NWAVES * 64), LDS_BYTES, stream, a);
#endif
}
```

Before: 1.239 ms.

## Bundle DPP reductions, fused final norm, pooling prefix sums, conv LDS staging and schedule tweaks

Replaces shuffle-based wave reductions with DPP and permlane-swap ops and swaps divide/sqrt for rsq/rcp intrinsics. It folds the sigmoid's -log2e scale into the gate epilogue and rebuilds the pooling mixer from shared hierarchical window sums. The conv module now computes the GLU once per block into LDS, and the modulation GEMV is retiled. The last FFN-down epilogue parks residuals in LDS so the final RMSNorm runs without re-reading X, and the layer-0 residual reads the inputs directly instead of copying them. GEMM stage issue order and the GU tile order are also adjusted. This is many independent changes, adding risk around LDS reuse and new barriers.

```diff
diff --git a/kernel.hip b/kernel.hip
--- a/kernel.hip
+++ b/kernel.hip
@@ -71,11 +71,12 @@
 __device__ __forceinline__ float bf_lo(unsigned w) { return __uint_as_float(w << 16); }
 __device__ __forceinline__ float bf_hi(unsigned w) { return __uint_as_float(w & 0xffff0000u); }
 __device__ __forceinline__ float sigmoidf_(float x) { return __builtin_amdgcn_rcpf(1.0f + __builtin_amdgcn_exp2f(-LOG2E * x)); }
-__device__ __forceinline__ float wave_sum(float v) {
-#pragma unroll
-    for (int o = 1; o < 64; o <<= 1) v += __shfl_xor(v, o);
-    return v;
-}
+__device__ __forceinline__ float max_xor32(float x) { const u32x2 r = __builtin_amdgcn_permlane32_swap(__float_as_uint(x), __float_as_uint(x), false, false); return fmaxf(__uint_as_float(r.x), __uint_as_float(r.y)); }
+__device__ __forceinline__ float sum_xor32(float x) { const u32x2 r = __builtin_amdgcn_permlane32_swap(__float_as_uint(x), __float_as_uint(x), false, false); return __uint_as_float(r.x) + __uint_as_float(r.y); }
+template <int CTRL> __device__ __forceinline__ float dpp_f(float v) { return __uint_as_float(__builtin_amdgcn_update_dpp(0u, __float_as_uint(v), CTRL, 0xf, 0xf, false)); }
+__device__ __forceinline__ float sum_xor16(float x) { const u32x2 r = __builtin_amdgcn_permlane16_swap(__float_as_uint(x), __float_as_uint(x), false, false); return __uint_as_float(r.x) + __uint_as_float(r.y); }
+__device__ __forceinline__ float sum8(float v) { v += dpp_f<0xB1>(v); v += dpp_f<0x4E>(v); v += dpp_f<0x141>(v); return v; }
+__device__ __forceinline__ float wave_sum(float v) { v = sum8(v); v += dpp_f<0x140>(v); v = sum_xor16(v); return sum_xor32(v); }
 __device__ __forceinline__ int pos_of_key(int t) { return (t & ~12) | ((t & 4) << 1) | ((t & 8) >> 1); }
 __device__ __forceinline__ int mod_row_of_pm(int pm) { return pm < 16 ? 0 : 1 + ((pm - 16) >> 2); }
 
@@ -109,10 +110,11 @@
     }
     __device__ bool next(int i, Unit& u) const {
         if (c >= nw || i > 2) return false;
+        const int j = c >> 3, per = (nwg - 2 * nw) / NXCD;
+        const bool hashalf = j < 2 * per;
+        if (hashalf) { if (i == 0) { tile_of(2 * nw + (j >> 1) * NXCD + (c & 7), u); u.half = 1 + (j & 1); return true; } tile_of((i - 1) * nw + c, u); u.half = 0; return true; }
         if (i < 2) { tile_of(i * nw + c, u); u.half = 0; return true; }
-        const int j = c >> 3, per = (nwg - 2 * nw) / NXCD;
-        if (j >= 2 * per) return false;
-        tile_of(2 * nw + (j >> 1) * NXCD + (c & 7), u); u.half = 1 + (j & 1); return true;
+        return false;
     }
 };
 
@@ -229,7 +231,7 @@
         for (int bj = 0; bj < 2; ++bj)
 #pragma unroll
             for (int n = 0; n < 2; ++n) { cv[bj][n] = *(const f32x4*)(c1 + (size_t)mr * NIN + cb + bj * 128 + 4 * n);
-                if (pn >= 9) cv[bj][n] += *(const f32x4*)(bgate + (cb - 2304) + bj * 128 + 4 * n); }
+                if (pn >= 9) { cv[bj][n] += *(const f32x4*)(bgate + (cb - 2304) + bj * 128 + 4 * n); cv[bj][n] = cv[bj][n] * -LOG2E; } }
         float rinvs[2][4];
 #pragma unroll
         for (int ai = 0; ai < 2; ++ai)
@@ -240,7 +242,7 @@
 #pragma unroll
             for (int m = 0; m < 4; ++m) {
                 const int row = pm * 256 + ai * 128 + wr * 64 + m * 16 + fr;
-                const float rinv = 1.0f / sqrtf(rinvs[ai][m] * (1.0f / D) + EPS);
+                const float rinv = __builtin_amdgcn_rsqf(rinvs[ai][m] * (1.0f / D) + EPS) * (pn >= 9 ? -LOG2E : 1.0f);
 #pragma unroll
                 for (int bj = 0; bj < 2; ++bj) {
                     const int col = cb + bj * 128;
@@ -266,7 +268,7 @@
                         *(u32x4*)(Cin + (size_t)row * 512 + (col - 1792)) = pk8(v0, v1);
                     } else {
 #pragma unroll
-                        for (int e = 0; e < 4; ++e) { v0[e] = sigmoidf_(v0[e]); v1[e] = sigmoidf_(v1[e]); }
+                        for (int e = 0; e < 4; ++e) { v0[e] = __builtin_amdgcn_rcpf(1.0f + __builtin_amdgcn_exp2f(v0[e])); v1[e] = __builtin_amdgcn_rcpf(1.0f + __builtin_amdgcn_exp2f(v1[e])); }
                         *(u32x4*)(G + (size_t)row * 3072 + (col - 2304)) = pk8(v0, v1);
                     }
                 }
@@ -334,7 +336,7 @@
 #pragma unroll
             for (int m = 0; m < 4; ++m) {
                 float s = ss[ai][m];
-                s += __shfl_xor(s, 16); s += __shfl_xor(s, 32);
+                s = sum_xor32(sum_xor16(s));
                 if (fq == 0) atomicAdd(rssn + u.pm * 256 + ai * 128 + wr * 64 + m * 16 + fr, s);
             }
     }
@@ -358,7 +360,7 @@
             for (int m = 0; m < 4; ++m) {
                 if (u.half == 2 - ai) continue;
                 const int row = u.pm * 256 + ai * 128 + wr * 64 + m * 16 + fr;
-                const float rinv = 1.0f / sqrtf(rinvs[ai][m] * (1.0f / D) + EPS);
+                const float rinv = __builtin_amdgcn_rsqf(rinvs[ai][m] * (1.0f / D) + EPS);
                 f32x4 o[2];
 #pragma unroll
                 for (int n = 0; n < 2; ++n) {
@@ -402,7 +404,6 @@
 #pragma unroll 1
     for (int t = 0; t < nt; ++t) {
         const int slot = t & 3;
-        if (t + 3 < nt) G192_STAGE((t + 3) & 3, t + 3);
         bf16x8 At[6][2], Bf[2][2];
         const LAS unsigned char* sb = lds + slot * SBYTES;
 #pragma unroll
@@ -413,6 +414,9 @@
         for (int m = 0; m < 6; ++m)
 #pragma unroll
             for (int k = 0; k < 2; ++k) At[m][k] = *(const LAS bf16x8*)(sb + aoffk[k] + m * 2048);
+        __builtin_amdgcn_sched_barrier(0);
+        if (t + 3 < nt) G192_STAGE((t + 3) & 3, t + 3);
+        __builtin_amdgcn_sched_barrier(0);
         G192_WAIT_L(0);
         __builtin_amdgcn_s_setprio(1);
 #pragma unroll
@@ -455,6 +459,7 @@
 };
 struct EpiRes192 {
     static constexpr bool BRANCH = false;
+    const float* xr0; const float* xr1;
     float* x; bf16_t* xg; const float* gate; const float* gsn; float* rssn;
     __device__ __forceinline__ void seg(g192::Acc6&, g192::Acc6&, int, int, int, int, int, int, int) const {}
     __device__ __forceinline__ void operator()(const g192::Acc6& acc, int pm, int pn, int wr, int wc, int fr, int fq) const {
@@ -464,7 +469,7 @@
         for (int m = 0; m < 6; ++m) {
             const int row = pm * 192 + wr * 96 + m * 16 + fr;
             const int mr = row < MP ? 0 : 1 + ((row - MP) >> 10);
-            const float* gp = gate + (size_t)mr * 6 * D + col; const float* sp = gsn + (size_t)mr * 6 * D + col; const float* xp = x + (size_t)row * D + col;
+            const float* gp = gate + (size_t)mr * 6 * D + col; const float* sp = gsn + (size_t)mr * 6 * D + col; const float* xp = (row < MP ? xr0 + (size_t)row * D : xr1 + (size_t)(row - MP) * D) + col;
             xv[m][0] = *(const f32x4*)xp; xv[m][1] = *(const f32x4*)(xp + 4);
             gt[m][0] = *(const f32x4*)gp; gt[m][1] = *(const f32x4*)(gp + 4); gs[m][0] = *(const f32x4*)sp; gs[m][1] = *(const f32x4*)(sp + 4);
         }
@@ -476,7 +481,35 @@
             *(f32x4*)xp = x0; *(f32x4*)(xp + 4) = x1;
             float ss = (x0[0] * x0[0] + x0[1] * x0[1]) + (x0[2] * x0[2] + x0[3] * x0[3]) + (x1[0] * x1[0] + x1[1] * x1[1]) + (x1[2] * x1[2] + x1[3] * x1[3]);
             *(u32x4*)(xg + (size_t)row * D + col) = pk8(x0 * gs[m][0], x1 * gs[m][1]);
-            ss += __shfl_xor(ss, 16); ss += __shfl_xor(ss, 32);
+            ss = sum_xor32(sum_xor16(ss));
+            if (fq == 0) atomicAdd(rssn + row, ss);
+        }
+    }
+};
+
+struct EpiLast192 {
+    static constexpr bool BRANCH = false;
+    const float* x; const float* gate; float* rssn; LAS f32x4* park;
+    __device__ __forceinline__ void seg(g192::Acc6&, g192::Acc6&, int, int, int, int, int, int, int) const {}
+    __device__ __forceinline__ void operator()(const g192::Acc6& acc, int pm, int pn, int wr, int wc, int fr, int fq) const {
+        const int col = pn * 128 + wc * 32 + 8 * fq;
+        f32x4 xv[6][2], gt[6][2];
+#pragma unroll
+        for (int m = 0; m < 6; ++m) {
+            const int row = pm * 192 + wr * 96 + m * 16 + fr;
+            const int mr = row < MP ? 0 : 1 + ((row - MP) >> 10);
+            const float* gp = gate + (size_t)mr * 6 * D + col; const float* xp = x + (size_t)row * D + col;
+            xv[m][0] = *(const f32x4*)xp; xv[m][1] = *(const f32x4*)(xp + 4);
+            gt[m][0] = *(const f32x4*)gp; gt[m][1] = *(const f32x4*)(gp + 4);
+        }
+        LAS f32x4* pk = park + (wr * 4 + wc) * 12 * 64 + fq * 16 + fr;
+#pragma unroll
+        for (int m = 0; m < 6; ++m) {
+            const int row = pm * 192 + wr * 96 + m * 16 + fr;
+            const f32x4 x0 = xv[m][0] + gt[m][0] * acc[m][0], x1 = xv[m][1] + gt[m][1] * acc[m][1];
+            pk[(2 * m) * 64] = x0; pk[(2 * m + 1) * 64] = x1;
+            float ss = (x0[0] * x0[0] + x0[1] * x0[1]) + (x0[2] * x0[2] + x0[3] * x0[3]) + (x1[0] * x1[0] + x1[1] * x1[1]) + (x1[2] * x1[2] + x1[3] * x1[3]);
+            ss = sum_xor32(sum_xor16(ss));
             if (fq == 0) atomicAdd(rssn + row, ss);
         }
     }
@@ -509,7 +542,7 @@
     float mx = fmaxf(fmaxf(s[0], s[1]), fmaxf(s[2], s[3]));
 #pragma unroll
     for (int i = 4; i < 16; i += 4) mx = fmaxf(mx, fmaxf(fmaxf(s[i], s[i + 1]), fmaxf(s[i + 2], s[i + 3])));
-    mx = fmaxf(mx, __shfl_xor(mx, 32));
+    mx = max_xor32(mx);
     const float mo = st.m, mn = fmaxf(mo, mx);
     st.m = mn;
     float ls = 0.f;
@@ -532,8 +565,8 @@
     st.o1 = __builtin_amdgcn_mfma_f32_32x32x16_bf16(f.v[1][1], p1, st.o1, 0, 0, 0);
 }
 __device__ __forceinline__ void attn_store(const AttnState& st, bf16_t* orow  , int hf) {
-    const float lt = st.l + __shfl_xor(st.l, 32);
-    const float inv = 1.0f / lt;
+    const float lt = sum_xor32(st.l);
+    const float inv = __builtin_amdgcn_rcpf(lt);
 #pragma unroll
     for (int g = 0; g < 4; ++g) {
         u32x2 a, b;
@@ -658,48 +691,68 @@
     const int row0 = unit * 8;
     const int L = row0 < MP ? 256 : 1024;
     const int sb = row0 < MP ? (row0 & ~255) : MP + ((row0 - MP) & ~1023);
-    const int hw = 1 << (lane >> 4);
+    const int g = lane >> 4, hw = 1 << g;
     const int t0 = row0 - sb;
-    u32x2 pv[24];
-#pragma unroll
-    for (int i = 0; i < 24; ++i) { int t = t0 - 8 + i; t = t < 0 ? 0 : (t > L - 1 ? L - 1 : t); pv[i] = *(const u32x2*)(P.Pin + (size_t)(sb + t) * PW + 4 * lane); }
+    u32x2 pv[23];
+#pragma unroll
+    for (int i = 0; i < 23; ++i) { int t = t0 - 8 + i; t = t < 0 ? 0 : (t > L - 1 ? L - 1 : t); pv[i] = *(const u32x2*)(P.Pin + (size_t)(sb + t) * PW + 4 * lane); }
+    f32x4 v[23];
+#pragma unroll
+    for (int i = 0; i < 23; ++i) { const int t = t0 - 8 + i; const bool ok = (t >= 0) && (t < L); const f32x4 u = up_bf4(pv[i]); v[i] = ok ? u : (f32x4){0.f, 0.f, 0.f, 0.f}; }
+    f32x4 w1[23], w2[22], w4[20];
+#pragma unroll
+    for (int i = 1; i < 23; ++i) w1[i] = v[i - 1] + v[i];
+#pragma unroll
+    for (int i = 2; i < 22; ++i) w2[i] = w1[i - 1] + w1[i + 1];
+#pragma unroll
+    for (int i = 4; i < 20; ++i) w4[i] = w2[i - 2] + w2[i + 2];
 #pragma unroll
     for (int tt = 0; tt < 8; ++tt) {
-        f32x4 sum = {0.f, 0.f, 0.f, 0.f}; float cnt = 0.f;
-#pragma unroll
-        for (int o = -8; o < 8; ++o) {
-            const int t = t0 + tt + o;
-            const bool in = (o >= -hw) && (o < hw) && (t >= 0) && (t < L);
-            const f32x4 v = up_bf4(pv[tt + o + 8]);
-            sum += in ? v : (f32x4){0.f, 0.f, 0.f, 0.f}; cnt += in ? 1.f : 0.f;
-        }
-        const f32x4 r = sum * __builtin_amdgcn_rcpf(cnt) - up_bf4(pv[tt + 8]);
+        const int c = tt + 8, t = t0 + tt;
+        const f32x4 w8 = w4[c - 4] + w4[c + 4];
+        const f32x4 s = g == 0 ? w1[c] : (g == 1 ? w2[c] : (g == 2 ? w4[c] : w8));
+        const int lo = t - hw < 0 ? 0 : t - hw, hi = t + hw > L ? L : t + hw;
+        const f32x4 r = s * __builtin_amdgcn_rcpf((float)(hi - lo)) - v[c];
         u32x2 w; w.x = pk2(r[0], r[1]); w.y = pk2(r[2], r[3]);
         *(u32x2*)(P.Abr + (size_t)(row0 + tt) * D + 512 + 4 * lane) = w;
     }
 }
-__device__ __forceinline__ void conv_unit(const PcPtrs& P, const LAS float* wl, int unit, int lane) {
+__device__ __forceinline__ void conv_unit(const PcPtrs& P, const LAS float* wl, LAS float* hl, int blk  , int wave, int lane) {
     constexpr int T = 8;
-    const int row0 = unit * T;
-    const int L = row0 < MP ? 256 : 1024;
-    const int sb = row0 < MP ? (row0 & ~255) : MP + ((row0 - MP) & ~1023);
-    const int t0 = row0 - sb;
-    f32x4 acc[T];
-    const f32x4 bias = *(const f32x4*)(P.bdw + 4 * lane);
-#pragma unroll
-    for (int tt = 0; tt < T; ++tt) acc[tt] = bias;
-#pragma unroll 1
-    for (int c = 0; c < 2; ++c) {
-        u32x2 ar[20], gr[20];
-#pragma unroll
-        for (int i = 0; i < 20; ++i) {
-            const int t = t0 - 15 + 20 * c + i;
+    const int rowb = blk * 64;
+    const int L = rowb < MP ? 256 : 1024;
+    const int sb = rowb < MP ? (rowb & ~255) : MP + ((rowb - MP) & ~1023);
+    const int t0b = rowb - sb;
+    __syncthreads();
+    {
+        u32x2 ar[12], gr[12];
+#pragma unroll
+        for (int i = 0; i < 12; ++i) {
+            const int t = t0b - 15 + 12 * wave + i;
             const bool ok = (t >= 0) && (t < L);
             const bf16_t* p = P.Cin + (size_t)(sb + (ok ? t : 0)) * 512 + 4 * lane;
             ar[i] = *(const u32x2*)p; gr[i] = *(const u32x2*)(p + 256);
             if (!ok) { ar[i] = (u32x2){0u, 0u}; }
         }
 #pragma unroll
+        for (int i = 0; i < 12; ++i) {
+            const f32x4 a = up_bf4(ar[i]), g = up_bf4(gr[i]);
+            f32x4 hh;
+#pragma unroll
+            for (int e = 0; e < 4; ++e) hh[e] = a[e] * sigmoidf_(g[e]);
+            *(LAS f32x4*)(hl + (12 * wave + i) * CW + 4 * lane) = hh;
+        }
+    }
+    LDS_WAIT(); __syncthreads();
+    const int row0 = rowb + T * wave;
+    const LAS float* hw_ = hl + (T * wave) * CW + 4 * lane;
+    f32x4 acc[T];
+    const f32x4 bias = *(const f32x4*)(P.bdw + 4 * lane);
+#pragma unroll
+    for (int tt = 0; tt < T; ++tt) acc[tt] = bias;
+#pragma unroll 1
+    for (int c = 0; c < 2; ++c) {
+#pragma unroll
         for (int g4 = 0; g4 < 5; ++g4) {
             const int s0 = 20 * c + 4 * g4;
             f32x4 tp[11];
@@ -707,10 +760,7 @@
             for (int q = 0; q < 11; ++q) tp[q] = *(const LAS f32x4*)(wl + (s0 + q) * CW + 4 * lane);
 #pragma unroll
             for (int i = 0; i < 4; ++i) {
-                const f32x4 a = up_bf4(ar[4 * g4 + i]), g = up_bf4(gr[4 * g4 + i]);
-                f32x4 hh;
-#pragma unroll
-                for (int e = 0; e < 4; ++e) hh[e] = a[e] * sigmoidf_(g[e]);
+                const f32x4 hh = *(const LAS f32x4*)(hw_ + (s0 + i) * CW);
 #pragma unroll
                 for (int tt = 0; tt < T; ++tt) acc[tt] += hh * tp[i - tt + 7];
             }
@@ -722,18 +772,14 @@
 #pragma unroll
     for (int tt = 0; tt < T; ++tt) s1[tt] = (acc[tt][0] + acc[tt][1]) + (acc[tt][2] + acc[tt][3]);
 #pragma unroll
-    for (int o = 1; o < 64; o <<= 1)
-#pragma unroll
-        for (int tt = 0; tt < T; ++tt) s1[tt] += __shfl_xor(s1[tt], o);
+    for (int tt = 0; tt < T; ++tt) s1[tt] = wave_sum(s1[tt]);
 #pragma unroll
     for (int tt = 0; tt < T; ++tt) { const float mu = s1[tt] * (1.0f / CW); acc[tt] = acc[tt] - mu; s2[tt] = (acc[tt][0] * acc[tt][0] + acc[tt][1] * acc[tt][1]) + (acc[tt][2] * acc[tt][2] + acc[tt][3] * acc[tt][3]); }
 #pragma unroll
-    for (int o = 1; o < 64; o <<= 1)
-#pragma unroll
-        for (int tt = 0; tt < T; ++tt) s2[tt] += __shfl_xor(s2[tt], o);
+    for (int tt = 0; tt < T; ++tt) s2[tt] = wave_sum(s2[tt]);
 #pragma unroll
     for (int tt = 0; tt < T; ++tt) {
-        const float rstd = 1.0f / sqrtf(s2[tt] * (1.0f / CW) + EPS);
+        const float rstd = __builtin_amdgcn_rsqf(s2[tt] * (1.0f / CW) + EPS);
         f32x4 y = acc[tt] * rstd * lg + lb;
 #pragma unroll
         for (int e = 0; e < 4; ++e) y[e] = y[e] * sigmoidf_(y[e]);
@@ -876,8 +922,7 @@
             float d0 = 0.f, d1 = 0.f, d2 = 0.f;
 #pragma unroll
             for (int q = 0; q < 8; ++q) { d0 += sh[0][q >> 2][q & 3] * w[q]; d1 += sh[1][q >> 2][q & 3] * w[q]; d2 += sh[2][q >> 2][q & 3] * w[q]; }
-#pragma unroll
-            for (int x = 1; x < 8; x <<= 1) { d0 += __shfl_xor(d0, x); d1 += __shfl_xor(d1, x); d2 += __shfl_xor(d2, x); }
+            d0 = sum8(d0); d1 = sum8(d1); d2 = sum8(d2);
             if (c == 0) { atomicAdd(csum + n0 + n, d0); atomicAdd(csum + N + n0 + n, d1); atomicAdd(csum + 2 * N + n0 + n, d2); }
         }
     }
@@ -996,15 +1041,20 @@
         LAS float* sil = (LAS float*)lds; LAS float* red = (LAS float*)(lds + 16384);
         for (int i = tid; i < 3 * D; i += NWAVES * 64) { const float s = i < D ? c_ctx[i] : cvec[i - D]; sil[i] = s * sigmoidf_(s); }
         __syncthreads();
-        for (int it = vcu; it < DEPTH * 24 * 8; it += G) {
-            const int l = it / 192, rem = it % 192, nc = rem >> 3, kq = rem & 7, k0 = kq * 128 + wave * 16, n0 = nc * 256 + 4 * lane;
-            const float* wp = w_mod + ((size_t)l * D + k0) * NMOD + n0;
-            f32x4 w[16];
-#pragma unroll
-            for (int kk = 0; kk < 16; ++kk) w[kk] = __builtin_nontemporal_load((const f32x4*)(wp + (size_t)kk * NMOD));
+        for (int it = vcu; it < DEPTH * 32 * 2; it += G) {
+            const int c = it >> 1, kh = it & 1, l = c >> 5, n0 = (c & 31) * 192, k0 = kh * 512 + wave * 64;
+            const float* wp = w_mod + ((size_t)l * D + k0) * NMOD + n0 + 4 * lane;
             f32x4 a0 = {0.f, 0.f, 0.f, 0.f}, a1 = a0, a2 = a0;
-#pragma unroll
-            for (int kk = 0; kk < 16; ++kk) { a0 += sil[k0 + kk] * w[kk]; a1 += sil[D + k0 + kk] * w[kk]; a2 += sil[2 * D + k0 + kk] * w[kk]; }
+            if (lane < 48) {
+#pragma unroll 1
+                for (int r4 = 0; r4 < 64; r4 += 16) {
+                    f32x4 w[16];
+#pragma unroll
+                    for (int kk = 0; kk < 16; ++kk) w[kk] = __builtin_nontemporal_load((const f32x4*)(wp + (size_t)(r4 + kk) * NMOD));
+#pragma unroll
+                    for (int kk = 0; kk < 16; ++kk) { a0 += sil[k0 + r4 + kk] * w[kk]; a1 += sil[D + k0 + r4 + kk] * w[kk]; a2 += sil[2 * D + k0 + r4 + kk] * w[kk]; }
+                }
+            }
 #pragma unroll
             for (int e = 0; e < 4; ++e) { red[(wave * 12 + e) * 64 + lane] = a0[e]; red[(wave * 12 + 4 + e) * 64 + lane] = a1[e]; red[(wave * 12 + 8 + e) * 64 + lane] = a2[e]; }
             __syncthreads();
@@ -1013,7 +1063,7 @@
 #pragma unroll
                 for (int ww = 0; ww < 8; ++ww) s += red[ww * 768 + o];
                 const int q = o >> 6, ln = o & 63, r = q >> 2, e = q & 3;
-                atomicAdd(MODRAW_W + (size_t)(l * 3 + r) * NMOD + nc * 256 + 4 * ln + e, s);
+                if (ln < 48) atomicAdd(MODRAW_W + (size_t)(l * 3 + r) * NMOD + n0 + 4 * ln + e, s);
             }
             __syncthreads();
         }
@@ -1061,7 +1111,6 @@
                 for (int j = 0; j < 4; ++j) {
                     const int col = 256 * j + 4 * lane;
                     const f32x4 v = *(const f32x4*)(xr + col);
-                    *(f32x4*)(X + (size_t)row * D + col) = v;
                     ss += (v[0] * v[0] + v[1] * v[1]) + (v[2] * v[2] + v[3] * v[3]);
                     const f32x4 sc = *(const f32x4*)(MODRAW + (size_t)mr * NMOD + D + col) + *(const f32x4*)(b_mod + D + col);
                     const f32x4 gg = *(const f32x4*)(norm1_g + col) * (sc + 1.0f);
@@ -1148,7 +1197,7 @@
                 LDS_WAIT(); __syncthreads();
                 if (!(rep_ && (MK_VAR == 2 || MK_VAR == 5))) attn_prompt_lds(AP, kl, vl, bh, wave, lane_p);
                 { const int it = bh * NWAVES + wave;
-                    if (it < 768) { if (!(rep_ && (MK_VAR == 3 || MK_VAR == 5))) conv_unit(PP, wl, it, lane_p); } }
+                    if (it < 768) { if (!(rep_ && (MK_VAR == 3 || MK_VAR == 5))) conv_unit(PP, wl, (LAS float*)(lds + 49152), bh, wave, lane_p); } }
                 if (I_MIX > 0 && bh >= 96 && l + 1 < DEPTH && !rep_) {
                     __syncthreads();
                     LAS float* scr = (LAS float*)(lds + wave * TP_BYTES);
@@ -1163,6 +1212,7 @@
         SEAM(p0 + 1);
         const int t192 = (bx & 7) * 32 + (bx >> 3), pm192 = t192 >> 3, pn192 = t192 & 7;
         const bool has192 = (G == 256);
+        const bool fuse_last = has192 && MK_REPEAT == 0 && IN(NPHASE - 2) && IN(NPHASE - 1);
         for (int rep_ = 0; rep_ < MK_REPS(2); ++rep_) { if (rep_) GRID_BAR();
         if (IN(p0 + 2)) { PHASE_PTRS();
             EpiBranch192 E{GT, MB};
@@ -1172,7 +1222,8 @@
         SEAML(p0 + 2, 4 * l + 1, 0);
         for (int rep_ = 0; rep_ < MK_REPS(5); ++rep_) { if (rep_) GRID_BAR();
         if (IN(p0 + 3)) { PHASE_PTRS();
-            EpiRes192 E{rep_ ? MF : X, rep_ ? ACT : XG, modt_l + 2 * D, modt_l + 3 * D, rep_ ? (float*)ABR : RSS + (size_t)(2 * l + 1) * M};
+            const float* xr0 = l == 0 ? x_prompt : X; const float* xr1 = l == 0 ? x_sample : X + (size_t)MP * D;
+            EpiRes192 E{xr0, xr1, X, XG, modt_l + 2 * D, modt_l + 3 * D, RSS + (size_t)(2 * l + 1) * M};
             if (has192) g192::gemm<EpiRes192>(lds, MB, D, WOUT + (size_t)l * D * D, D, pm192, pn192, 16, E);
         }
         }
@@ -1201,16 +1252,38 @@
         SEAML(p0 + 4, 4 * l + 3, 0);
         for (int rep_ = 0; rep_ < MK_REPS(6); ++rep_) { if (rep_) GRID_BAR();
         if (IN(p0 + 5)) { PHASE_PTRS();
-            EpiRes192 E{rep_ ? MF : X, rep_ ? MB : XG, modt_l + 5 * D, MODT + (size_t)((l + 1) % DEPTH) * 3 * 6 * D, rep_ ? (float*)ABR : RSS + (size_t)(2 * l + 2) * M};
-            if (has192) g192::gemm<EpiRes192>(lds, ACT, FFN, WDN + (size_t)l * D * FFN, FFN, pm192, pn192, FFN / 64, E);
+            if (l + 1 == DEPTH && fuse_last) {
+                EpiLast192 E{X, modt_l + 5 * D, RSS + (size_t)(2 * l + 2) * M, (LAS f32x4*)lds};
+                g192::gemm<EpiLast192>(lds, ACT, FFN, WDN + (size_t)l * D * FFN, FFN, pm192, pn192, FFN / 64, E);
+            } else {
+                EpiRes192 E{X, X + (size_t)MP * D, X, XG, modt_l + 5 * D, MODT + (size_t)((l + 1) % DEPTH) * 3 * 6 * D, RSS + (size_t)(2 * l + 2) * M};
+                if (has192) g192::gemm<EpiRes192>(lds, ACT, FFN, WDN + (size_t)l * D * FFN, FFN, pm192, pn192, FFN / 64, E);
+            }
         }
         }
         SEAML(p0 + 5, 4 * l + 4, (l + 1 < DEPTH) ? 24 * (l + 1) : 0);
     }
+    if (IN(NPHASE - 1) && G == 256 && MK_REPEAT == 0 && IN(NPHASE - 2)) { PHASE_PTRS();
+        int lane_f = lane; asm volatile("" : "+v"(lane_f));
+        const int t192 = (bx & 7) * 32 + (bx >> 3), pm192 = t192 >> 3, pn192 = t192 & 7, wr = wave >> 2, wc = wave & 3, fr = lane_f & 15, fq = lane_f >> 4;
+        const int col = pn192 * 128 + wc * 32 + 8 * fq;
+        const f32x4 g0 = *(const f32x4*)(final_g + col), g1 = *(const f32x4*)(final_g + col + 4);
+        const LAS f32x4* pk = (const LAS f32x4*)lds + wave * 12 * 64 + lane_f;
+        float ss[6];
+#pragma unroll
+        for (int m = 0; m < 6; ++m) ss[m] = RSS[(size_t)8 * M + pm192 * 192 + wr * 96 + m * 16 + fr];
+#pragma unroll
+        for (int m = 0; m < 6; ++m) {
+            const int row = pm192 * 192 + wr * 96 + m * 16 + fr;
+            const float rinv = __builtin_amdgcn_rsqf(ss[m] * (1.0f / D) + EPS);
+            float* yp = args.out + OUT_Y + (size_t)row * D + col;
+            __builtin_nontemporal_store(pk[(2 * m) * 64] * rinv * g0, (f32x4*)yp); __builtin_nontemporal_store(pk[(2 * m + 1) * 64] * rinv * g1, (f32x4*)(yp + 4));
+        }
+    } else
     if (IN(NPHASE - 1)) { PHASE_PTRS();
         for (int row0 = (bx >> 3) * NWAVES + wave; row0 < M / 8; row0 += (G >> 3) * NWAVES) {
             const int row = (bx & 7) * (M / 8) + row0;
-            const float rinv = 1.0f / sqrtf(RSS[(size_t)8 * M + row] * (1.0f / D) + EPS);
+            const float rinv = __builtin_amdgcn_rsqf(RSS[(size_t)8 * M + row] * (1.0f / D) + EPS);
 #pragma unroll
             for (int j = 0; j < 4; ++j) {
                 const int col = 256 * j + 4 * lane;
```

New measurement: 1.185 ms. 1.05x faster.
